# Kernel optimization log

Hardware: AMD Instinct MI355X
Metric: run time of the kernel (lower is better)

The kernel has to match this reference:

```python
"""Hybrid decoder trunk: DEPTH layers of parallel head groups (sliding-window GQA with attention sinks + HGRN2 gated linear recurrence) sharing one input and one output projection, followed by a SwiGLU FFN, with sandwich RMSNorm and gated per-layer input embeddings.

Inputs:  x (BATCH, SEQ, D_MODEL) f32, p (DEPTH, BATCH, SEQ, 256) f32, positions (BATCH, SEQ) int32, per-layer parameters stacked on a leading DEPTH axis.
Output:  (BATCH, SEQ, D_MODEL) residual stream after DEPTH layers.
"""
import jax, jax.numpy as jnp
from jax import lax
import numpy as np

D_MODEL = 2048
BATCH = 4
SEQ = 4096
DEPTH = 2

D_MIX = D_MODEL
ATTN_WIDTH = D_MIX // 2
HGRN_WIDTH = D_MIX - ATTN_WIDTH
HEAD_DIM = 64
N_Q_HEADS = ATTN_WIDTH // HEAD_DIM
N_KV_HEADS = 4
Q_PER_KV = N_Q_HEADS // N_KV_HEADS
WINDOW = 128
ATTN_BLOCK = WINDOW
ROPE_THETA = 10000.0
MASK_VALUE = -1e30
HGRN_EXPAND = 128
HGRN_HEADS = HGRN_WIDTH // HGRN_EXPAND
HGRN_VDIM = HGRN_WIDTH // HGRN_HEADS
HGRN_CHUNK = 64
D_FF = ((8 * D_MODEL // 3 + 255) // 256) * 256
D_PLE = 256
RMS_EPS = 1e-6
KV_WIDTH = N_KV_HEADS * HEAD_DIM
IN_SIZES = (ATTN_WIDTH, KV_WIDTH, KV_WIDTH, HGRN_WIDTH, HGRN_WIDTH, HGRN_WIDTH, HGRN_WIDTH)
SPLIT_POINTS = tuple(int(v) for v in np.cumsum(IN_SIZES)[:-1])
D_IN = sum(IN_SIZES)


def rms_norm(x, gain):
    xf = x.astype(jnp.float32)
    y = xf * lax.rsqrt(jnp.mean(xf * xf, axis=-1, keepdims=True) + RMS_EPS)
    return (y * gain.astype(jnp.float32)).astype(x.dtype)


def rope(x, positions):
    half = HEAD_DIM // 2
    inv_freq = ROPE_THETA ** (-jnp.arange(half, dtype=jnp.float32) / half)
    ang = positions.astype(jnp.float32)[..., None] * inv_freq
    cos = jnp.cos(ang)[:, :, None, :]
    sin = jnp.sin(ang)[:, :, None, :]
    xf = x.astype(jnp.float32)
    x1, x2 = xf[..., :half], xf[..., half:]
    out = jnp.concatenate([x1 * cos - x2 * sin, x2 * cos + x1 * sin], axis=-1)
    return out.astype(x.dtype)


def sliding_window_attention(q, k, v, sinks):
    B, S = q.shape[0], q.shape[1]
    nb = S // ATTN_BLOCK
    L = ATTN_BLOCK
    qb = q.reshape(B, nb, L, N_KV_HEADS, Q_PER_KV, HEAD_DIM)
    kb = k.reshape(B, nb, L, N_KV_HEADS, HEAD_DIM)
    vb = v.reshape(B, nb, L, N_KV_HEADS, HEAD_DIM)
    prev = lambda t: jnp.concatenate([jnp.zeros_like(t[:, :1]), t[:, :-1]], axis=1)
    kk = jnp.concatenate([prev(kb), kb], axis=2)
    vv = jnp.concatenate([prev(vb), vb], axis=2)
    scores = jnp.einsum('bnqhgd,bnkhd->bnhgqk', qb, kk,
                        preferred_element_type=jnp.float32) * (HEAD_DIM ** -0.5)
    qi = jnp.arange(L)[:, None] + L
    ki = jnp.arange(2 * L)[None, :]
    rel = qi - ki
    band = (rel >= 0) & (rel < WINDOW)
    valid = band[None] & ((jnp.arange(nb)[:, None, None] > 0) | (ki >= L)[None])
    scores = jnp.where(valid[None, :, None, None], scores, MASK_VALUE)
    sink = sinks.astype(jnp.float32).reshape(N_KV_HEADS, Q_PER_KV)[None, None, :, :, None, None]
    m = jnp.maximum(jnp.max(scores, axis=-1, keepdims=True), sink)
    e = jnp.exp(scores - m)
    probs = e / (jnp.sum(e, axis=-1, keepdims=True) + jnp.exp(sink - m))
    out = jnp.einsum('bnhgqk,bnkhd->bnqhgd', probs.astype(vv.dtype), vv)
    return out.reshape(B, S, N_Q_HEADS * HEAD_DIM)


def hgrn2_chunkwise(q, k, v, log_f):
    B, S = q.shape[0], q.shape[1]
    nc = S // HGRN_CHUNK
    C = HGRN_CHUNK

    def to_chunks(t):
        return t.astype(jnp.float32).reshape(B, nc, C, HGRN_HEADS, t.shape[-1]).transpose(1, 0, 3, 2, 4)

    qc, kc, vc, gc = to_chunks(q), to_chunks(k), to_chunks(v), to_chunks(log_f)
    causal = jnp.tril(jnp.ones((C, C), dtype=bool))

    def step(state, inp):
        q_, k_, v_, g_ = inp
        b = jnp.cumsum(g_, axis=2)
        diff = b[:, :, :, None, :] - b[:, :, None, :, :]
        decay = jnp.exp(jnp.where(causal[None, None, :, :, None], diff, MASK_VALUE))
        a = jnp.einsum('bhtk,bhsk,bhtsk->bhts', q_, k_, decay)
        o = jnp.einsum('bhts,bhsv->bhtv', a, v_) + \
            jnp.einsum('bhtk,bhkv->bhtv', q_ * jnp.exp(b), state)
        b_last = b[:, :, -1:, :]
        new_state = state * jnp.exp(b_last)[:, :, 0, :, None] + \
            jnp.einsum('bhsk,bhsv->bhkv', k_ * jnp.exp(b_last - b), v_)
        return new_state, o

    s0 = jnp.zeros((B, HGRN_HEADS, HGRN_EXPAND, HGRN_VDIM), jnp.float32)
    _, o = lax.scan(step, s0, (qc, kc, vc, gc))
    return o.transpose(1, 0, 3, 2, 4).reshape(B, S, HGRN_HEADS, HGRN_VDIM)


def hybrid_mixer(h, positions, w_in, sinks, lb, attn_gain, hgrn_gain, w_out):
    B, S = h.shape[0], h.shape[1]
    proj = h @ w_in
    q, k, v, hq, hf, hi, hg = jnp.split(proj, SPLIT_POINTS, axis=-1)
    q = rope(q.reshape(B, S, N_Q_HEADS, HEAD_DIM), positions)
    k = rope(k.reshape(B, S, N_KV_HEADS, HEAD_DIM), positions)
    v = v.reshape(B, S, N_KV_HEADS, HEAD_DIM)
    attn = rms_norm(sliding_window_attention(q, k, v, sinks), attn_gain)
    z = hf.astype(jnp.float32)
    lbf = lb.astype(jnp.float32)
    f = lbf + (1.0 - lbf) * jax.nn.sigmoid(z)
    log_f = jnp.log(f)
    k_in = (1.0 - lbf) * jax.nn.sigmoid(-z)
    hq_ = jax.nn.silu(hq.astype(jnp.float32))
    shp = (B, S, HGRN_HEADS, HGRN_EXPAND)
    o = hgrn2_chunkwise(hq_.reshape(shp), k_in.reshape(shp),
                        hi.reshape(B, S, HGRN_HEADS, HGRN_VDIM), log_f.reshape(shp))
    o = rms_norm(o, hgrn_gain.reshape(HGRN_HEADS, HGRN_VDIM)).reshape(B, S, HGRN_WIDTH)
    hgrn = (o * jax.nn.silu(hg.astype(jnp.float32))).astype(h.dtype)
    return jnp.concatenate([attn, hgrn], axis=-1) @ w_out


def setup_inputs(seed: int = 0) -> dict:
    key = jax.random.key(seed)
    ks = jax.random.split(key, 24)
    f32 = jnp.float32
    nrm = lambda k, shape, scale: jax.random.normal(k, shape, f32) * scale
    gain = lambda k, shape: 1.0 + 0.05 * jax.random.normal(k, shape, f32)
    offsets = jax.random.randint(ks[2], (BATCH, 1), 0, 1024, dtype=jnp.int32)
    positions = offsets + jnp.arange(SEQ, dtype=jnp.int32)[None, :]
    return {
        "x": nrm(ks[0], (BATCH, SEQ, D_MODEL), 1.0),
        "p": nrm(ks[1], (DEPTH, BATCH, SEQ, D_PLE), 1.0),
        "positions": positions,
        "w_in": nrm(ks[3], (DEPTH, D_MODEL, D_IN), D_MODEL ** -0.5),
        "attn_sinks": nrm(ks[4], (DEPTH, N_Q_HEADS), 1.0),
        "hgrn_lb_logits": nrm(ks[5], (DEPTH, HGRN_WIDTH), 0.5),
        "attn_out_gain": gain(ks[6], (DEPTH, ATTN_WIDTH)),
        "hgrn_out_gain": gain(ks[7], (DEPTH, HGRN_WIDTH)),
        "w_out": nrm(ks[8], (DEPTH, D_MIX, D_MODEL), D_MIX ** -0.5),
        "pre_mix_gain": gain(ks[9], (DEPTH, D_MODEL)),
        "post_mix_gain": gain(ks[10], (DEPTH, D_MODEL)),
        "pre_ffn_gain": gain(ks[11], (DEPTH, D_MODEL)),
        "post_ffn_gain": gain(ks[12], (DEPTH, D_MODEL)),
        "w_ffn_gate": nrm(ks[13], (DEPTH, D_MODEL, D_FF), D_MODEL ** -0.5),
        "w_ffn_up": nrm(ks[14], (DEPTH, D_MODEL, D_FF), D_MODEL ** -0.5),
        "w_ffn_down": nrm(ks[15], (DEPTH, D_FF, D_MODEL), D_FF ** -0.5),
        "ple_gain": gain(ks[16], (DEPTH, D_MODEL)),
        "w_ple_gate": nrm(ks[17], (DEPTH, D_MODEL, D_MODEL), D_MODEL ** -0.5),
        "w_ple_proj": nrm(ks[18], (DEPTH, D_PLE, D_MODEL), 0.5 * D_PLE ** -0.5),
    }


def reference(x, p, positions, w_in, attn_sinks, hgrn_lb_logits, attn_out_gain, hgrn_out_gain,
              w_out, pre_mix_gain, post_mix_gain, pre_ffn_gain, post_ffn_gain,
              w_ffn_gate, w_ffn_up, w_ffn_down, ple_gain, w_ple_gate, w_ple_proj):
    lb_soft = jax.nn.softmax(hgrn_lb_logits.astype(jnp.float32), axis=0)
    lower_bounds = jnp.cumsum(lb_soft, axis=0) - lb_soft[0:1]
    for i in range(DEPTH):
        h = rms_norm(x, pre_mix_gain[i])
        m = hybrid_mixer(h, positions, w_in[i], attn_sinks[i], lower_bounds[i],
                         attn_out_gain[i], hgrn_out_gain[i], w_out[i])
        x = x + rms_norm(m, post_mix_gain[i])
        h = rms_norm(x, pre_ffn_gain[i])
        f = (jax.nn.silu(h @ w_ffn_gate[i]) * (h @ w_ffn_up[i])) @ w_ffn_down[i]
        x = x + rms_norm(f, post_ffn_gain[i])
        gate = jax.nn.sigmoid(rms_norm(x, ple_gain[i]) @ w_ple_gate[i])
        x = x + (p[i] @ w_ple_proj[i]) * gate
    return x
```

## Files before the change

kernel.hip:

```cpp
#include <hip/hip_runtime.h>
#include <hip/hip_cooperative_groups.h>
#include <cstdio>
#include <cstdint>
namespace cg = cooperative_groups;

#ifndef PH
#define PH 63
#endif
#ifndef NAIVE_MIX
#define NAIVE_MIX 0
#endif

namespace pg8 {
#define PG8_LAS __attribute__((address_space(3)))
typedef unsigned short bf16_t;
typedef short bf16x8 __attribute__((ext_vector_type(8)));
typedef float f32x4 __attribute__((ext_vector_type(4)));
typedef unsigned u32x4 __attribute__((ext_vector_type(4)));
constexpr int BM = 256, BK = 64, HALF = 128, HTB = HALF * BK * 2, STAGE_BYTES = 8 * HTB, NXCD = 8, WGM = 8;

__host__ __device__ __forceinline__ int lds_byte(int r, int c) { const int st = (r >> 4) * 2 + (c >> 5), rr = r & 15, cc = c & 31, ob = rr * 64 + cc * 2; return st * 1024 + (ob ^ (((ob >> 9) & 1) << 5)); }
__host__ __device__ __forceinline__ void stage_rc(int b, int& R, int& C) { const int st = b / 1024, sb = b % 1024, swz = sb ^ (((sb >> 9) & 1) << 5); R = (st >> 1) * 16 + swz / 64; C = (st & 1) * 32 + (swz % 64) / 2; }
__host__ __device__ __forceinline__ int perm32(int rho) { const int n = rho >> 4, i = rho & 15; return 8 * (i >> 2) + 4 * n + (i & 3); }

struct Unit { int pm, pn; };
struct Gemm { const bf16_t* A; const bf16_t* Bt; int M, N, K; };

struct StaticOrder {
    int nM, nN, nwg, G, c;
    __host__ __device__ void init(int M, int N, int G_, int c_) { nM = M / BM; nN = N / BM; nwg = nM * nN; G = G_; c = c_; }
    __host__ __device__ bool next(int i, Unit& u) const {
        const long L = (long)i * G + c; if (L >= nwg) return false;
        int wgid = (int)L; { const int q = nwg / NXCD, r = nwg % NXCD, xcd = wgid % NXCD, off = wgid / NXCD; wgid = (xcd < r ? xcd * (q + 1) : r * (q + 1) + (xcd - r) * q) + off; }
        const int nig = WGM * nN, gid = wgid / nig, fm = gid * WGM, gsz = (nM - fm) < WGM ? (nM - fm) : WGM;
        u.pm = fm + ((wgid % nig) % gsz); u.pn = (wgid % nig) / gsz; return true;
    }
    __device__ __forceinline__ void a_ready(const Unit&) const {}
    __device__ __forceinline__ void done(const Unit&) const {}
};

__device__ __forceinline__ unsigned cvt_pk_bf16(float lo, float hi) { unsigned r; asm volatile("v_cvt_pk_bf16_f32 %0, %1, %2" : "=v"(r) : "v"(lo), "v"(hi)); return r; }

template <class Epi, class Sched, bool ALIGN_EPI = false, bool SP2 = false>
__device__ __forceinline__ void gemm_phase(PG8_LAS unsigned char* lds, const Gemm g, const Sched& S, const Epi& E, int tid_in) {
    int tid_ = tid_in; asm volatile("" : "+v"(tid_));
    const int tid = tid_, wid = __builtin_amdgcn_readfirstlane(tid >> 6), lane = tid & 63, wr = wid >> 2, wc = wid & 3, fr = lane & 15, fq = lane >> 4;
    const int K = g.K, nt = K / BK;
    unsigned voffA[2], voffB[2];
#pragma unroll
    for (int i = 0; i < 2; ++i) { int R, C; stage_rc(tid * 16 + i * 8192, R, C); const int Rb = Epi::PERM ? ((R & ~31) + perm32(R & 31)) : R;
        voffA[i] = (unsigned)(R * K + C) * 2u; voffB[i] = (unsigned)(Rb * K + C) * 2u; }
    const size_t kstep = (size_t)(BK * 2);
    const size_t hstep = (size_t)HALF * K * 2;
    const size_t tstep = 2 * hstep;
    const unsigned ldsw = (unsigned)wid * 1024u;
    const int aoff = lds_byte(wr * 64 + fr, fq * 8), boff = lds_byte(wc * 32 + fr, fq * 8);
#define PG8_SA(b, h) (((b) * 2 + (h)) * HTB)
#define PG8_SB(b, h) ((4 + (b) * 2 + (h)) * HTB)
#define PG8_STAGE(bufoff, gbase, voff) do { _Pragma("unroll") for (int _i = 0; _i < 2; ++_i) \
        __builtin_amdgcn_global_load_lds((const unsigned*)((const char*)(gbase) + (voff)[_i]), (PG8_LAS unsigned*)(lds + (bufoff) + ldsw + _i * 8192), 16, 0, 0); } while (0)
#define PG8_LDA(dst, b, h) do { _Pragma("unroll") for (int m = 0; m < 4; ++m) _Pragma("unroll") for (int k = 0; k < 2; ++k) dst[m][k] = *(const PG8_LAS bf16x8*)(lds + PG8_SA(b, h) + aoff + m * 2048 + k * 1024); } while (0)
#define PG8_LDB(dst, b, h) do { _Pragma("unroll") for (int n = 0; n < 2; ++n) _Pragma("unroll") for (int k = 0; k < 2; ++k) dst[n][k] = *(const PG8_LAS bf16x8*)(lds + PG8_SB(b, h) + boff + n * 2048 + k * 1024); } while (0)
#define PG8_MMA(ai, bj, At, Bt) do { __builtin_amdgcn_s_setprio(1); _Pragma("unroll") for (int m = 0; m < 4; ++m) _Pragma("unroll") for (int n = 0; n < 2; ++n) _Pragma("unroll") for (int k = 0; k < 2; ++k) \
        acc[ai][bj][m][n] = __builtin_amdgcn_mfma_f32_16x16x32_bf16(Bt[n][k], At[m][k], acc[ai][bj][m][n], 0, 0, 0); __builtin_amdgcn_s_setprio(0); } while (0)
#define PG8_WAIT_V(n) asm volatile("s_waitcnt vmcnt(" #n ")" ::: "memory")
#define PG8_WAIT_L(n) asm volatile("s_waitcnt lgkmcnt(" #n ")" ::: "memory")
#define PG8_BAR __builtin_amdgcn_s_barrier()
#define PG8_SCHED __builtin_amdgcn_sched_barrier(0)
    Unit cur, nxt; int ui = 0;
    if (!S.next(0, cur)) return;
    f32x4 acc[2][2][4][2];
#pragma unroll
    for (int a = 0; a < 2; ++a)
#pragma unroll
        for (int b = 0; b < 2; ++b)
#pragma unroll
            for (int m = 0; m < 4; ++m)
#pragma unroll
                for (int n = 0; n < 2; ++n) acc[a][b][m][n] = (f32x4){0.f, 0.f, 0.f, 0.f};
    bf16x8 At[4][2], B0[2][2], B1[2][2];
    const char* cA = (const char*)g.A + (size_t)cur.pm * tstep; const char* cB = (const char*)g.Bt + (size_t)cur.pn * tstep;
    S.a_ready(cur);
    if constexpr (SP2) {
        PG8_STAGE(PG8_SB(0, 0), cB, voffB); PG8_STAGE(PG8_SB(0, 1), cB + hstep, voffB); PG8_STAGE(PG8_SA(0, 0), cA, voffA); PG8_STAGE(PG8_SA(0, 1), cA + hstep, voffA);
        if (wr == 1) PG8_BAR;
        PG8_WAIT_V(2); PG8_BAR;
        PG8_STAGE(PG8_SB(1, 0), cB + kstep, voffB); PG8_STAGE(PG8_SA(1, 0), cA + kstep, voffA); PG8_STAGE(PG8_SB(1, 1), cB + hstep + kstep, voffB);
        PG8_WAIT_V(6); PG8_BAR;
    } else {
        PG8_STAGE(PG8_SB(0, 0), cB, voffB); PG8_STAGE(PG8_SA(0, 0), cA, voffA); PG8_STAGE(PG8_SB(0, 1), cB + hstep, voffB); PG8_STAGE(PG8_SA(0, 1), cA + hstep, voffA);
        if (wr == 1) PG8_BAR;
        PG8_WAIT_V(4); PG8_BAR;
        PG8_STAGE(PG8_SB(1, 0), cB + kstep, voffB); PG8_STAGE(PG8_SA(1, 0), cA + kstep, voffA); PG8_STAGE(PG8_SB(1, 1), cB + hstep + kstep, voffB);
        PG8_WAIT_V(6); PG8_BAR;
    }
    for (;;) {
        const bool has_next = S.next(ui + 1, nxt);
        const char* nA = has_next ? (const char*)g.A + (size_t)nxt.pm * tstep : cA; const char* nB = has_next ? (const char*)g.Bt + (size_t)nxt.pn * tstep : cB;
        for (int t = 0; t < nt; t += 2) {
            const bool last = (t == nt - 2);
            const char* a1 = cA + (size_t)(t + 1) * kstep;
            const char* a2 = last ? nA : cA + (size_t)(t + 2) * kstep; const char* b2 = last ? nB : cB + (size_t)(t + 2) * kstep;
            const char* a3 = a2 + kstep; const char* b3 = b2 + kstep;
            if (last && has_next) S.a_ready(nxt);
            if constexpr (Epi::MID) { if (t == E.kmid) { int l2 = lane; asm volatile("" : "+v"(l2)); E.mid(acc, cur, wr, wc, l2 & 15, l2 >> 4); } }
            if constexpr (SP2) {
            PG8_LDB(B0, 0, 0); PG8_LDB(B1, 0, 1); PG8_SCHED; PG8_LDA(At, 0, 0); PG8_STAGE(PG8_SA(1, 1), a1 + hstep, voffA);
            PG8_WAIT_V(8); PG8_WAIT_L(0); PG8_BAR; PG8_MMA(0, 0, At, B0); PG8_MMA(0, 1, At, B1); PG8_BAR; PG8_SCHED;
            PG8_LDA(At, 0, 1); PG8_STAGE(PG8_SB(0, 0), b2, voffB); PG8_STAGE(PG8_SB(0, 1), b2 + hstep, voffB); PG8_STAGE(PG8_SA(0, 0), a2, voffA);
            PG8_WAIT_V(8); PG8_WAIT_L(0); PG8_BAR; PG8_MMA(1, 0, At, B0); PG8_MMA(1, 1, At, B1); PG8_BAR; PG8_SCHED;
            PG8_LDB(B0, 1, 0); PG8_LDB(B1, 1, 1); PG8_SCHED; PG8_LDA(At, 1, 0); PG8_STAGE(PG8_SA(0, 1), a2 + hstep, voffA);
            PG8_WAIT_V(8); PG8_WAIT_L(0); PG8_BAR; PG8_MMA(0, 0, At, B0); PG8_MMA(0, 1, At, B1); PG8_BAR; PG8_SCHED;
            PG8_LDA(At, 1, 1); PG8_STAGE(PG8_SB(1, 0), b3, voffB); PG8_STAGE(PG8_SB(1, 1), b3 + hstep, voffB); PG8_STAGE(PG8_SA(1, 0), a3, voffA);
            PG8_WAIT_V(8); PG8_WAIT_L(0); PG8_BAR; PG8_MMA(1, 0, At, B0); PG8_MMA(1, 1, At, B1); PG8_BAR; PG8_SCHED;
            } else {
            PG8_LDB(B0, 0, 0); PG8_SCHED; PG8_LDA(At, 0, 0); PG8_STAGE(PG8_SA(1, 1), a1 + hstep, voffA);
            PG8_WAIT_L(8); PG8_BAR; PG8_WAIT_L(0); PG8_MMA(0, 0, At, B0); PG8_BAR; PG8_SCHED;
            PG8_LDB(B1, 0, 1); PG8_STAGE(PG8_SB(0, 0), b2, voffB);
            PG8_BAR; PG8_WAIT_L(0); PG8_MMA(0, 1, At, B1); PG8_BAR;
            PG8_LDA(At, 0, 1); PG8_STAGE(PG8_SA(0, 0), a2, voffA);
            PG8_BAR; PG8_WAIT_L(0); PG8_MMA(1, 0, At, B0); PG8_BAR; PG8_SCHED;
            PG8_STAGE(PG8_SB(0, 1), b2 + hstep, voffB);
            PG8_WAIT_V(6); PG8_BAR; PG8_MMA(1, 1, At, B1); PG8_BAR;
            PG8_LDB(B0, 1, 0); PG8_SCHED; PG8_LDA(At, 1, 0); PG8_STAGE(PG8_SA(0, 1), a2 + hstep, voffA);
            PG8_WAIT_L(8); PG8_BAR; PG8_WAIT_L(0); PG8_MMA(0, 0, At, B0); PG8_BAR; PG8_SCHED;
            PG8_LDB(B1, 1, 1); PG8_STAGE(PG8_SB(1, 0), b3, voffB);
            PG8_BAR; PG8_WAIT_L(0); PG8_MMA(0, 1, At, B1); PG8_BAR;
            PG8_LDA(At, 1, 1); PG8_STAGE(PG8_SA(1, 0), a3, voffA);
            PG8_BAR; PG8_WAIT_L(0); PG8_MMA(1, 0, At, B0); PG8_BAR; PG8_SCHED;
            PG8_STAGE(PG8_SB(1, 1), b3 + hstep, voffB);
            PG8_WAIT_V(6); PG8_BAR; PG8_MMA(1, 1, At, B1); PG8_BAR;
            }
        }
        if constexpr (ALIGN_EPI) { if (wr == 0) PG8_BAR; }
        { int l2 = lane; asm volatile("" : "+v"(l2)); E(acc, cur, wr, wc, l2 & 15, l2 >> 4); }
        if (!has_next) break;
#pragma unroll
        for (int a = 0; a < 2; ++a)
#pragma unroll
            for (int b = 0; b < 2; ++b)
#pragma unroll
                for (int m = 0; m < 4; ++m)
#pragma unroll
                    for (int n = 0; n < 2; ++n) acc[a][b][m][n] = (f32x4){0.f, 0.f, 0.f, 0.f};
        cur = nxt; cA = nA; cB = nB; ++ui;
        if constexpr (ALIGN_EPI) { if (wr == 1) PG8_BAR; }
    }
    PG8_WAIT_V(0);
    if constexpr (!ALIGN_EPI) { if (wr == 0) PG8_BAR; }
    PG8_BAR;
#undef PG8_SA
#undef PG8_SB
#undef PG8_STAGE
#undef PG8_LDA
#undef PG8_LDB
#undef PG8_MMA
#undef PG8_WAIT_V
#undef PG8_WAIT_L
#undef PG8_BAR
#undef PG8_SCHED
}
}

using pg8::bf16_t; using pg8::f32x4; using pg8::u32x4; using pg8::Unit; using pg8::cvt_pk_bf16;
#define LAS __attribute__((address_space(3)))
constexpr int NB = 4, SEQ = 4096, T = NB * SEQ, DM = 2048, DIN = 5632, DFF = 5632, DPLE = 256, DEPTH = 2;
constexpr float EPS = 1e-6f;
constexpr float LOG2E = 1.4426950408889634f;
constexpr float QSCALE = 0.125f * LOG2E;
constexpr int NWAVES = 8, NTHR = 512;
constexpr int LDS_BYTES = 147456;

constexpr size_t MiB = 1u << 20;
constexpr size_t WS_STAT = 0;
constexpr size_t WS_LBT = 768 * 1024;
constexpr size_t WS_BAR = 800 * 1024;
constexpr size_t WS_CS = 1 * MiB;
constexpr size_t WS_W = 5 * MiB;
constexpr size_t WL_IN = 0, WL_OUT = 22 * MiB, WL_GU = 30 * MiB, WL_DOWN = 74 * MiB, WL_PG = 96 * MiB, WL_PP = 104 * MiB, WL_SIZE = 105 * MiB;
constexpr size_t WS_PBF = 215 * MiB;
constexpr size_t WS_HA = 231 * MiB;
constexpr size_t WS_R = 295 * MiB;
constexpr size_t WS_QH = WS_R, WS_K = WS_R + 64 * MiB, WS_V = WS_R + 72 * MiB, WS_G = WS_R + 80 * MiB, WS_KIN = WS_R + 144 * MiB, WS_HI = WS_R + 176 * MiB, WS_HG = WS_R + 208 * MiB;
constexpr size_t WS_M = WS_G, WS_ACT = WS_R, WS_F = WS_R + 176 * MiB, WS_PP = WS_R;
constexpr size_t WS_DEC = WS_R + 240 * MiB;
constexpr size_t WS_END = WS_DEC + 1 * MiB;
enum { SQ_X = 0, SQ_A = 2, SQ_M = 4, SQ_2 = 6, SQ_F = 8, SQ_3 = 10 };

__constant__ double c_invf[32] = {1.0, 0.7498942093324559, 0.5623413251903491, 0.4216965034285822, 0.31622776601683794, 0.23713737056616552, 0.1778279410038923, 0.1333521432163324, 0.09999999999999999, 0.07498942093324558, 0.056234132519034905, 0.042169650342858224, 0.03162277660168379, 0.023713737056616554, 0.01778279410038923, 0.013335214321633239, 0.01, 0.007498942093324559, 0.005623413251903491, 0.004216965034285822, 0.0031622776601683794, 0.002371373705661655, 0.0017782794100389228, 0.0013335214321633238, 0.001, 0.0007498942093324559, 0.000562341325190349, 0.00042169650342858224, 0.00031622776601683794, 0.00023713737056616554, 0.0001778279410038923, 0.0001333521432163324};

__device__ __forceinline__ float bf2f(unsigned h) { return __uint_as_float(h << 16); }
__device__ __forceinline__ float bflo(unsigned w) { return __uint_as_float(w << 16); }
__device__ __forceinline__ float bfhi(unsigned w) { return __uint_as_float(w & 0xffff0000u); }
__device__ __forceinline__ unsigned f2bf(float f) { unsigned u = __float_as_uint(f); return (u + 0x7fffu + ((u >> 16) & 1u)) >> 16; }
__device__ __forceinline__ unsigned pk2(float lo, float hi) { return f2bf(lo) | (f2bf(hi) << 16); }
__device__ __forceinline__ float shx(float v, int lane, int m) { return __int_as_float(__builtin_amdgcn_ds_bpermute((lane ^ m) << 2, __float_as_int(v))); }
__device__ __forceinline__ float wave_sum(float v, int lane) {
#pragma unroll
    for (int o = 1; o < 64; o <<= 1) v += shx(v, lane, o);
    return v;
}
__device__ __forceinline__ float sigmoidf_(float z) { return 1.0f / (1.0f + __expf(-z)); }
__device__ __forceinline__ float siluf_(float z) { return z / (1.0f + __expf(-z)); }

struct EpiIn {
    static constexpr bool PERM = true, MID = false;
    int kmid;
    const float* ssqX; const float* cs; const float* lb;
    bf16_t* QH; bf16_t* Kb; bf16_t* Vb; float* G; bf16_t* KIN; bf16_t* HI; bf16_t* HG;
    __device__ __forceinline__ void mid(f32x4 (&acc)[2][2][4][2], const Unit& u, int wr, int wc, int fr, int fq) const {}
    __device__ __forceinline__ void operator()(const f32x4 (&acc)[2][2][4][2], const Unit& u, int wr, int wc, int fr, int fq) const {
        const int pn = u.pn;
#pragma unroll
        for (int ai = 0; ai < 2; ++ai)
#pragma unroll
            for (int m = 0; m < 4; ++m) {
                const int row = u.pm * 256 + ai * 128 + wr * 64 + m * 16 + fr;
                const float rs = rsqrtf(ssqX[row] * (1.0f / DM) + EPS);
                if (pn <= 4) {
                    const int d0 = 8 * fq;
                    const f32x4 c0 = *(const f32x4*)(cs + (size_t)row * 64 + d0), c1 = *(const f32x4*)(cs + (size_t)row * 64 + d0 + 4);
                    const f32x4 s0 = *(const f32x4*)(cs + (size_t)row * 64 + 32 + d0), s1 = *(const f32x4*)(cs + (size_t)row * 64 + 32 + d0 + 4);
                    const float sc = (pn < 4) ? rs * QSCALE : rs;
                    const f32x4 a0 = acc[ai][0][m][0] * sc, a1 = acc[ai][0][m][1] * sc, b0 = acc[ai][1][m][0] * sc, b1 = acc[ai][1][m][1] * sc;
                    const f32x4 o10 = a0 * c0 - b0 * s0, o11 = a1 * c1 - b1 * s1, o20 = b0 * c0 + a0 * s0, o21 = b1 * c1 + a1 * s1;
                    u32x4 w1, w2;
                    w1.x = cvt_pk_bf16(o10[0], o10[1]); w1.y = cvt_pk_bf16(o10[2], o10[3]); w1.z = cvt_pk_bf16(o11[0], o11[1]); w1.w = cvt_pk_bf16(o11[2], o11[3]);
                    w2.x = cvt_pk_bf16(o20[0], o20[1]); w2.y = cvt_pk_bf16(o20[2], o20[3]); w2.z = cvt_pk_bf16(o21[0], o21[1]); w2.w = cvt_pk_bf16(o21[2], o21[3]);
                    bf16_t* dst = (pn < 4) ? (QH + (size_t)row * 2048 + (pn * 4 + wc) * 64 + d0) : (Kb + (size_t)row * 256 + wc * 64 + d0);
                    *(u32x4*)dst = w1; *(u32x4*)(dst + 32) = w2;
                } else {
#pragma unroll
                    for (int bj = 0; bj < 2; ++bj) {
                        const int cl = bj * 128 + wc * 32 + 8 * fq;
                        f32x4 v0 = acc[ai][bj][m][0] * rs, v1 = acc[ai][bj][m][1] * rs;
                        if (pn == 5) {
                            u32x4 w; w.x = cvt_pk_bf16(v0[0], v0[1]); w.y = cvt_pk_bf16(v0[2], v0[3]); w.z = cvt_pk_bf16(v1[0], v1[1]); w.w = cvt_pk_bf16(v1[2], v1[3]);
                            *(u32x4*)(Vb + (size_t)row * 256 + cl) = w;
                        } else if (pn < 10) {
                            const int c = (pn - 6) * 256 + cl;
#pragma unroll
                            for (int j = 0; j < 4; ++j) { v0[j] = siluf_(v0[j]); v1[j] = siluf_(v1[j]); }
                            u32x4 w; w.x = cvt_pk_bf16(v0[0], v0[1]); w.y = cvt_pk_bf16(v0[2], v0[3]); w.z = cvt_pk_bf16(v1[0], v1[1]); w.w = cvt_pk_bf16(v1[2], v1[3]);
                            *(u32x4*)(QH + (size_t)row * 2048 + 1024 + c) = w;
                        } else if (pn < 14) {
                            const int c = (pn - 10) * 256 + cl;
                            const f32x4 l0 = *(const f32x4*)(lb + c), l1 = *(const f32x4*)(lb + c + 4);
                            f32x4 g0, g1, k0, k1;
#pragma unroll
                            for (int j = 0; j < 4; ++j) {
                                { const float z = fminf(fmaxf(v0[j], -30.f), 30.f), e = __expf(-z), sg = 1.0f / (1.0f + e), om = 1.0f - l0[j]; g0[j] = __logf(l0[j] + om * sg); k0[j] = om * e * sg; }
                                { const float z = fminf(fmaxf(v1[j], -30.f), 30.f), e = __expf(-z), sg = 1.0f / (1.0f + e), om = 1.0f - l1[j]; g1[j] = __logf(l1[j] + om * sg); k1[j] = om * e * sg; }
                            }
                            *(f32x4*)(G + (size_t)row * 1024 + c) = g0; *(f32x4*)(G + (size_t)row * 1024 + c + 4) = g1;
                            u32x4 w; w.x = cvt_pk_bf16(k0[0], k0[1]); w.y = cvt_pk_bf16(k0[2], k0[3]); w.z = cvt_pk_bf16(k1[0], k1[1]); w.w = cvt_pk_bf16(k1[2], k1[3]);
                            *(u32x4*)(KIN + (size_t)row * 1024 + c) = w;
                        } else if (pn < 18) {
                            const int c = (pn - 14) * 256 + cl;
                            u32x4 w; w.x = cvt_pk_bf16(v0[0], v0[1]); w.y = cvt_pk_bf16(v0[2], v0[3]); w.z = cvt_pk_bf16(v1[0], v1[1]); w.w = cvt_pk_bf16(v1[2], v1[3]);
                            *(u32x4*)(HI + (size_t)row * 1024 + c) = w;
                        } else {
                            const int c = (pn - 18) * 256 + cl;
#pragma unroll
                            for (int j = 0; j < 4; ++j) { v0[j] = siluf_(v0[j]); v1[j] = siluf_(v1[j]); }
                            u32x4 w; w.x = cvt_pk_bf16(v0[0], v0[1]); w.y = cvt_pk_bf16(v0[2], v0[3]); w.z = cvt_pk_bf16(v1[0], v1[1]); w.w = cvt_pk_bf16(v1[2], v1[3]);
                            *(u32x4*)(HG + (size_t)row * 1024 + c) = w;
                        }
                    }
                }
                asm volatile("" ::: "memory");
            }
    }
};

template <bool MIDS> struct EpiRowSsq {
    static constexpr bool PERM = true, MID = MIDS;
    int kmid;
    bf16_t* O; float* ssq; const float* ssqA;
    __device__ __forceinline__ void mid(f32x4 (&acc)[2][2][4][2], const Unit& u, int wr, int wc, int fr, int fq) const {
#pragma unroll
        for (int ai = 0; ai < 2; ++ai)
#pragma unroll
            for (int m = 0; m < 4; ++m) {
                const int row = u.pm * 256 + ai * 128 + wr * 64 + m * 16 + fr;
                const float s = rsqrtf(ssqA[row] * (1.0f / 1024.0f) + EPS);
#pragma unroll
                for (int bj = 0; bj < 2; ++bj)
#pragma unroll
                    for (int n = 0; n < 2; ++n) acc[ai][bj][m][n] = acc[ai][bj][m][n] * s;
            }
    }
    __device__ __forceinline__ void operator()(const f32x4 (&acc)[2][2][4][2], const Unit& u, int wr, int wc, int fr, int fq) const {
#pragma unroll
        for (int ai = 0; ai < 2; ++ai)
#pragma unroll
            for (int m = 0; m < 4; ++m) {
                const int row = u.pm * 256 + ai * 128 + wr * 64 + m * 16 + fr;
                float q = 0.f;
#pragma unroll
                for (int bj = 0; bj < 2; ++bj) {
                    const f32x4 v0 = acc[ai][bj][m][0], v1 = acc[ai][bj][m][1];
                    q += (v0[0] * v0[0] + v0[1] * v0[1]) + (v0[2] * v0[2] + v0[3] * v0[3]) + (v1[0] * v1[0] + v1[1] * v1[1]) + (v1[2] * v1[2] + v1[3] * v1[3]);
                    u32x4 w; w.x = cvt_pk_bf16(v0[0], v0[1]); w.y = cvt_pk_bf16(v0[2], v0[3]); w.z = cvt_pk_bf16(v1[0], v1[1]); w.w = cvt_pk_bf16(v1[2], v1[3]);
                    *(u32x4*)(O + (size_t)row * 2048 + u.pn * 256 + bj * 128 + wc * 32 + 8 * fq) = w;
                }
                q += shx(q, fq * 16 + fr, 16); q += shx(q, fq * 16 + fr, 32);
                if (fq == 0) atomicAdd(ssq + row, q);
                asm volatile("" ::: "memory");
            }
    }
};

struct EpiGU {
    static constexpr bool PERM = true, MID = false;
    int kmid;
    const float* ssq2; bf16_t* ACT;
    __device__ __forceinline__ void mid(f32x4 (&acc)[2][2][4][2], const Unit& u, int wr, int wc, int fr, int fq) const {}
    __device__ __forceinline__ void operator()(const f32x4 (&acc)[2][2][4][2], const Unit& u, int wr, int wc, int fr, int fq) const {
#pragma unroll
        for (int ai = 0; ai < 2; ++ai)
#pragma unroll
            for (int m = 0; m < 4; ++m) {
                const int row = u.pm * 256 + ai * 128 + wr * 64 + m * 16 + fr;
                const float rs = rsqrtf(ssq2[row] * (1.0f / DM) + EPS);
                f32x4 o0, o1;
#pragma unroll
                for (int j = 0; j < 4; ++j) {
                    const float g0 = acc[ai][0][m][0][j] * rs, u0 = acc[ai][1][m][0][j] * rs, g1 = acc[ai][0][m][1][j] * rs, u1 = acc[ai][1][m][1][j] * rs;
                    o0[j] = siluf_(g0) * u0; o1[j] = siluf_(g1) * u1;
                }
                u32x4 w; w.x = cvt_pk_bf16(o0[0], o0[1]); w.y = cvt_pk_bf16(o0[2], o0[3]); w.z = cvt_pk_bf16(o1[0], o1[1]); w.w = cvt_pk_bf16(o1[2], o1[3]);
                *(u32x4*)(ACT + (size_t)row * DFF + u.pn * 128 + wc * 32 + 8 * fq) = w;
                asm volatile("" ::: "memory");
            }
    }
};

struct EpiPlain {
    static constexpr bool PERM = true, MID = false;
    int kmid;
    bf16_t* O;
    __device__ __forceinline__ void mid(f32x4 (&acc)[2][2][4][2], const Unit& u, int wr, int wc, int fr, int fq) const {}
    __device__ __forceinline__ void operator()(const f32x4 (&acc)[2][2][4][2], const Unit& u, int wr, int wc, int fr, int fq) const {
#pragma unroll
        for (int ai = 0; ai < 2; ++ai)
#pragma unroll
            for (int m = 0; m < 4; ++m) {
                const int row = u.pm * 256 + ai * 128 + wr * 64 + m * 16 + fr;
#pragma unroll
                for (int bj = 0; bj < 2; ++bj) {
                    const f32x4 v0 = acc[ai][bj][m][0], v1 = acc[ai][bj][m][1];
                    u32x4 w; w.x = cvt_pk_bf16(v0[0], v0[1]); w.y = cvt_pk_bf16(v0[2], v0[3]); w.z = cvt_pk_bf16(v1[0], v1[1]); w.w = cvt_pk_bf16(v1[2], v1[3]);
                    *(u32x4*)(O + (size_t)row * 2048 + u.pn * 256 + bj * 128 + wc * 32 + 8 * fq) = w;
                }
                asm volatile("" ::: "memory");
            }
    }
};

struct EpiPle {
    static constexpr bool PERM = true, MID = false;
    int kmid;
    const float* ssq3; const bf16_t* PP; float* X; bf16_t* HA; float* ssqN; int has_next;
    __device__ __forceinline__ void mid(f32x4 (&acc)[2][2][4][2], const Unit& u, int wr, int wc, int fr, int fq) const {}
    __device__ __forceinline__ void operator()(const f32x4 (&acc)[2][2][4][2], const Unit& u, int wr, int wc, int fr, int fq) const {
#pragma unroll
        for (int ai = 0; ai < 2; ++ai)
#pragma unroll
            for (int m = 0; m < 4; ++m) {
                const int row = u.pm * 256 + ai * 128 + wr * 64 + m * 16 + fr;
                const float rs = rsqrtf(ssq3[row] * (1.0f / DM) + EPS);
                float q = 0.f;
#pragma unroll
                for (int bj = 0; bj < 2; ++bj) {
                    const size_t off = (size_t)row * 2048 + u.pn * 256 + bj * 128 + wc * 32 + 8 * fq;
                    const u32x4 pw = *(const u32x4*)(PP + off);
                    f32x4 x0 = *(const f32x4*)(X + off), x1 = *(const f32x4*)(X + off + 4);
                    const f32x4 v0 = acc[ai][bj][m][0] * rs, v1 = acc[ai][bj][m][1] * rs;
                    x0[0] += bflo(pw.x) * sigmoidf_(v0[0]); x0[1] += bfhi(pw.x) * sigmoidf_(v0[1]); x0[2] += bflo(pw.y) * sigmoidf_(v0[2]); x0[3] += bfhi(pw.y) * sigmoidf_(v0[3]);
                    x1[0] += bflo(pw.z) * sigmoidf_(v1[0]); x1[1] += bfhi(pw.z) * sigmoidf_(v1[1]); x1[2] += bflo(pw.w) * sigmoidf_(v1[2]); x1[3] += bfhi(pw.w) * sigmoidf_(v1[3]);
                    *(f32x4*)(X + off) = x0; *(f32x4*)(X + off + 4) = x1;
                    if (has_next) {
                        q += (x0[0] * x0[0] + x0[1] * x0[1]) + (x0[2] * x0[2] + x0[3] * x0[3]) + (x1[0] * x1[0] + x1[1] * x1[1]) + (x1[2] * x1[2] + x1[3] * x1[3]);
                        u32x4 w; w.x = cvt_pk_bf16(x0[0], x0[1]); w.y = cvt_pk_bf16(x0[2], x0[3]); w.z = cvt_pk_bf16(x1[0], x1[1]); w.w = cvt_pk_bf16(x1[2], x1[3]);
                        *(u32x4*)(HA + off) = w;
                    }
                }
                if (has_next) { q += shx(q, fq * 16 + fr, 16); q += shx(q, fq * 16 + fr, 32); if (fq == 0) atomicAdd(ssqN + row, q); }
                asm volatile("" ::: "memory");
            }
    }
};

__device__ __forceinline__ void tr_item(const float* W, int ldw, int K, int k0, int n0, bf16_t* WT, int prow0, const float* gain, LAS float* scr, int lane) {
#pragma unroll 8
    for (int i = 0; i < 32; ++i) { const int kk = 2 * i + (lane >> 5); float w = W[(size_t)(k0 + kk) * ldw + n0 + (lane & 31)]; if (gain) w *= gain[k0 + kk]; scr[kk * 33 + (lane & 31)] = w; }
    asm volatile("s_waitcnt lgkmcnt(0)" ::: "memory");
    const int c = lane & 7;
#pragma unroll
    for (int j = 0; j < 4; ++j) { const int n = (lane >> 3) + 8 * j; const LAS float* s = scr + (8 * c) * 33 + n;
        u32x4 o; o.x = pk2(s[0 * 33], s[1 * 33]); o.y = pk2(s[2 * 33], s[3 * 33]); o.z = pk2(s[4 * 33], s[5 * 33]); o.w = pk2(s[6 * 33], s[7 * 33]);
        *(u32x4*)(WT + (size_t)(prow0 + n) * K + k0 + 8 * c) = o; }
    asm volatile("s_waitcnt lgkmcnt(0)" ::: "memory");
}

struct Args { const void* in[19]; float* out; unsigned char* ws; };

__device__ __forceinline__ void row_phase(const float* xsrc, float* xdst, const bf16_t* Mb, const float* ssqIn, const float* gain, bf16_t* HA, float* ssqOut, int gw, int ngw, int lane) {
    for (int row = gw; row < T; row += ngw) {
        const float rm = rsqrtf(ssqIn[row] * (1.0f / DM) + EPS);
        float ss = 0.f;
#pragma unroll
        for (int j = 0; j < 4; ++j) {
            const int c = j * 512 + lane * 8; const size_t off = (size_t)row * 2048 + c;
            const u32x4 mv = *(const u32x4*)(Mb + off);
            f32x4 x0 = *(const f32x4*)(xsrc + off), x1 = *(const f32x4*)(xsrc + off + 4);
            const f32x4 g0 = *(const f32x4*)(gain + c), g1 = *(const f32x4*)(gain + c + 4);
            x0[0] += bflo(mv.x) * rm * g0[0]; x0[1] += bfhi(mv.x) * rm * g0[1]; x0[2] += bflo(mv.y) * rm * g0[2]; x0[3] += bfhi(mv.y) * rm * g0[3];
            x1[0] += bflo(mv.z) * rm * g1[0]; x1[1] += bfhi(mv.z) * rm * g1[1]; x1[2] += bflo(mv.w) * rm * g1[2]; x1[3] += bfhi(mv.w) * rm * g1[3];
            *(f32x4*)(xdst + off) = x0; *(f32x4*)(xdst + off + 4) = x1;
            u32x4 w; w.x = pk2(x0[0], x0[1]); w.y = pk2(x0[2], x0[3]); w.z = pk2(x1[0], x1[1]); w.w = pk2(x1[2], x1[3]);
            *(u32x4*)(HA + off) = w;
            ss += (x0[0] * x0[0] + x0[1] * x0[1]) + (x0[2] * x0[2] + x0[3] * x0[3]) + (x1[0] * x1[0] + x1[1] * x1[1]) + (x1[2] * x1[2] + x1[3] * x1[3]);
        }
        ss = wave_sum(ss, lane);
        if (lane == 0) ssqOut[row] = ss;
    }
}

__device__ __forceinline__ void attn_naive(bf16_t* QH, const bf16_t* Kb, const bf16_t* Vb, const float* sinks, float* ssqA, int gtid, int nthr) {
    for (int item = gtid; item < T * 16; item += nthr) {
        const int head = item / T, row = item % T, b = row / SEQ, t = row % SEQ, hk = head >> 2;
        float q[64], acc[64];
        const u32x4* qp = (const u32x4*)(QH + (size_t)row * 2048 + head * 64);
#pragma unroll
        for (int c = 0; c < 8; ++c) { const u32x4 w = qp[c]; q[8 * c] = bflo(w.x); q[8 * c + 1] = bfhi(w.x); q[8 * c + 2] = bflo(w.y); q[8 * c + 3] = bfhi(w.y); q[8 * c + 4] = bflo(w.z); q[8 * c + 5] = bfhi(w.z); q[8 * c + 6] = bflo(w.w); q[8 * c + 7] = bfhi(w.w); }
#pragma unroll
        for (int d = 0; d < 64; ++d) acc[d] = 0.f;
        float mx = sinks[head] * LOG2E, l = 1.0f;
        const int j0 = t - 127 < 0 ? 0 : t - 127;
        for (int j = j0; j <= t; ++j) {
            const size_t kr = (size_t)(b * SEQ + j) * 256 + hk * 64;
            const u32x4* kp = (const u32x4*)(Kb + kr);
            float s = 0.f;
#pragma unroll
            for (int c = 0; c < 8; ++c) { const u32x4 w = kp[c]; s += q[8 * c] * bflo(w.x) + q[8 * c + 1] * bfhi(w.x) + q[8 * c + 2] * bflo(w.y) + q[8 * c + 3] * bfhi(w.y) + q[8 * c + 4] * bflo(w.z) + q[8 * c + 5] * bfhi(w.z) + q[8 * c + 6] * bflo(w.w) + q[8 * c + 7] * bfhi(w.w); }
            if (s > mx) { const float cf = exp2f(mx - s); l *= cf;
#pragma unroll
                for (int d = 0; d < 64; ++d) acc[d] *= cf;
                mx = s; }
            const float p = exp2f(s - mx); l += p;
            const u32x4* vp = (const u32x4*)(Vb + kr);
#pragma unroll
            for (int c = 0; c < 8; ++c) { const u32x4 w = vp[c]; acc[8 * c] += p * bflo(w.x); acc[8 * c + 1] += p * bfhi(w.x); acc[8 * c + 2] += p * bflo(w.y); acc[8 * c + 3] += p * bfhi(w.y); acc[8 * c + 4] += p * bflo(w.z); acc[8 * c + 5] += p * bfhi(w.z); acc[8 * c + 6] += p * bflo(w.w); acc[8 * c + 7] += p * bfhi(w.w); }
        }
        const float il = 1.0f / l; float ss = 0.f;
        u32x4* op = (u32x4*)(QH + (size_t)row * 2048 + head * 64);
#pragma unroll
        for (int c = 0; c < 8; ++c) {
            float o[8];
#pragma unroll
            for (int e = 0; e < 8; ++e) { o[e] = acc[8 * c + e] * il; ss += o[e] * o[e]; }
            u32x4 w; w.x = pk2(o[0], o[1]); w.y = pk2(o[2], o[3]); w.z = pk2(o[4], o[5]); w.w = pk2(o[6], o[7]); op[c] = w;
        }
        atomicAdd(ssqA + row, ss);
    }
}

__device__ __forceinline__ void hgrn_naive(const bf16_t* QH, const bf16_t* KIN, const float* G, const bf16_t* HI, float* tmpO, int item, int lane) {
    const int bh = item >> 1, b = bh >> 3, h = bh & 7, v = (item & 1) * 64 + lane;
    float S[128];
#pragma unroll
    for (int k = 0; k < 128; ++k) S[k] = 0.f;
    int z = 0; asm volatile("v_mov_b32 %0, 0" : "=v"(z));
    for (int t = 0; t < SEQ; ++t) {
        const size_t row = (size_t)b * SEQ + t;
        const float vv = bf2f(HI[row * 1024 + h * 128 + v]);
        const u32x4* qp = (const u32x4*)(QH + row * 2048 + 1024 + h * 128 + z);
        const u32x4* kp = (const u32x4*)(KIN + row * 1024 + h * 128 + z);
        const f32x4* gp = (const f32x4*)(G + row * 1024 + h * 128 + z);
        float o = 0.f;
#pragma unroll
        for (int c = 0; c < 16; ++c) {
            const u32x4 qw = qp[c], kw = kp[c]; const f32x4 g0 = gp[2 * c], g1 = gp[2 * c + 1];
            const float qq[8] = {bflo(qw.x), bfhi(qw.x), bflo(qw.y), bfhi(qw.y), bflo(qw.z), bfhi(qw.z), bflo(qw.w), bfhi(qw.w)};
            const float kk[8] = {bflo(kw.x), bfhi(kw.x), bflo(kw.y), bfhi(kw.y), bflo(kw.z), bfhi(kw.z), bflo(kw.w), bfhi(kw.w)};
            const float gg[8] = {g0[0], g0[1], g0[2], g0[3], g1[0], g1[1], g1[2], g1[3]};
#pragma unroll
            for (int e = 0; e < 8; ++e) { const float f = __expf(gg[e]); S[8 * c + e] = f * S[8 * c + e] + kk[e] * vv; o += S[8 * c + e] * qq[e]; }
        }
        tmpO[row * 1024 + h * 128 + v] = o;
    }
}
__device__ __forceinline__ void hgrn_norm_naive(const float* tmpO, const bf16_t* HG, bf16_t* QH, int gw, int ngw, int lane) {
    for (int row = gw; row < T; row += ngw) {
        const size_t off = (size_t)row * 1024 + lane * 16;
        f32x4 o[4]; float ss = 0.f;
#pragma unroll
        for (int j = 0; j < 4; ++j) { o[j] = *(const f32x4*)(tmpO + off + 4 * j); ss += (o[j][0] * o[j][0] + o[j][1] * o[j][1]) + (o[j][2] * o[j][2] + o[j][3] * o[j][3]); }
        ss += shx(ss, lane, 1); ss += shx(ss, lane, 2); ss += shx(ss, lane, 4);
        const float r = rsqrtf(ss * (1.0f / 128.0f) + EPS);
        const u32x4 g0 = *(const u32x4*)(HG + off), g1 = *(const u32x4*)(HG + off + 8);
        u32x4 w0, w1;
        w0.x = pk2(o[0][0] * r * bflo(g0.x), o[0][1] * r * bfhi(g0.x)); w0.y = pk2(o[0][2] * r * bflo(g0.y), o[0][3] * r * bfhi(g0.y));
        w0.z = pk2(o[1][0] * r * bflo(g0.z), o[1][1] * r * bfhi(g0.z)); w0.w = pk2(o[1][2] * r * bflo(g0.w), o[1][3] * r * bfhi(g0.w));
        w1.x = pk2(o[2][0] * r * bflo(g1.x), o[2][1] * r * bfhi(g1.x)); w1.y = pk2(o[2][2] * r * bflo(g1.y), o[2][3] * r * bfhi(g1.y));
        w1.z = pk2(o[3][0] * r * bflo(g1.z), o[3][1] * r * bfhi(g1.z)); w1.w = pk2(o[3][2] * r * bflo(g1.w), o[3][3] * r * bfhi(g1.w));
        bf16_t* dst = QH + (size_t)row * 2048 + 1024 + lane * 16;
        *(u32x4*)dst = w0; *(u32x4*)(dst + 8) = w1;
    }
}


typedef float f32x16 __attribute__((ext_vector_type(16)));
typedef short bf16x8 __attribute__((ext_vector_type(8)));
typedef unsigned u32x2 __attribute__((ext_vector_type(2)));
__device__ __forceinline__ int crow(int r, int hi) { return (r & 3) + 8 * (r >> 2) + 4 * hi; }
__device__ __forceinline__ bf16x8 pack8(float a0, float a1, float a2, float a3, float a4, float a5, float a6, float a7) {
    u32x4 w; w.x = cvt_pk_bf16(a0, a1); w.y = cvt_pk_bf16(a2, a3); w.z = cvt_pk_bf16(a4, a5); w.w = cvt_pk_bf16(a6, a7); return __builtin_bit_cast(bf16x8, w);
}
constexpr int AT_KSTR = 144, AT_VSTR = 528, AT_VOFF = 256 * AT_KSTR;

__device__ __forceinline__ void attn_unit(LAS unsigned char* lds, bf16_t* QH, const bf16_t* Kb, const bf16_t* Vb, const float* sinks, float* ssqA, int unit, int tid, int lane, int wave) {
    const int hk = unit & 3, n = (unit >> 2) & 31, b = unit >> 7;
    const long rowbase = (long)b * SEQ + n * 128 - 128;
    LAS unsigned char* Ks = lds; LAS unsigned char* Vt = lds + AT_VOFF;
#pragma unroll
    for (int i = 0; i < 4; ++i) {
        const int row = (tid >> 3) + 64 * i; u32x4 v = (u32x4){0u, 0u, 0u, 0u};
        if (n > 0 || row >= 128) v = *(const u32x4*)(Kb + (rowbase + row) * 256 + hk * 64 + (tid & 7) * 8);
        *(LAS u32x4*)(Ks + row * AT_KSTR + (tid & 7) * 16) = v;
    }
#pragma unroll
    for (int i = 0; i < 4; ++i) {
        const int key = lane + 64 * i; u32x4 v = (u32x4){0u, 0u, 0u, 0u};
        if (n > 0 || key >= 128) v = *(const u32x4*)(Vb + (rowbase + key) * 256 + hk * 64 + wave * 8);
        LAS unsigned short* vp = (LAS unsigned short*)(Vt + (wave * 8) * AT_VSTR + key * 2);
        vp[0 * 264] = (unsigned short)(v.x & 0xffffu); vp[1 * 264] = (unsigned short)(v.x >> 16); vp[2 * 264] = (unsigned short)(v.y & 0xffffu); vp[3 * 264] = (unsigned short)(v.y >> 16);
        vp[4 * 264] = (unsigned short)(v.z & 0xffffu); vp[5 * 264] = (unsigned short)(v.z >> 16); vp[6 * 264] = (unsigned short)(v.w & 0xffffu); vp[7 * 264] = (unsigned short)(v.w >> 16);
    }
    __syncthreads();
    const int g = wave >> 1, qh = wave & 1, head = hk * 4 + g, r = lane & 31, h = lane >> 5;
    const float sink2 = sinks[head] * LOG2E;
    for (int qt = 0; qt < 2; ++qt) {
        const int t0 = 64 * qh + 32 * qt, t = t0 + r;
        const size_t qrow = (size_t)b * SEQ + n * 128 + t;
        bf16_t* qp = QH + qrow * 2048 + head * 64;
        bf16x8 qf[4];
#pragma unroll
        for (int s4 = 0; s4 < 4; ++s4) qf[s4] = *(const bf16x8*)(qp + 16 * s4 + 8 * h);
        f32x16 S[5];
#pragma unroll
        for (int jt = 0; jt < 5; ++jt) {
            const int kb = t0 + 32 * jt;
            f32x16 a = {};
#pragma unroll
            for (int s4 = 0; s4 < 4; ++s4) { const bf16x8 kf = *(const LAS bf16x8*)(Ks + (kb + r) * AT_KSTR + (16 * s4 + 8 * h) * 2); a = __builtin_amdgcn_mfma_f32_32x32x16_bf16(kf, qf[s4], a, 0, 0, 0); }
            S[jt] = a;
        }
        float mx = sink2;
#pragma unroll
        for (int jt = 0; jt < 5; ++jt)
#pragma unroll
            for (int rg = 0; rg < 16; ++rg) {
                const int ki = t0 + 32 * jt + crow(rg, h);
                const bool ok = (ki > t) && (ki <= t + 128) && (n > 0 || ki >= 128);
                const float v = ok ? S[jt][rg] : -1e30f; S[jt][rg] = v; mx = fmaxf(mx, v);
            }
        mx = fmaxf(mx, shx(mx, lane, 32));
        float l = 0.f;
#pragma unroll
        for (int jt = 0; jt < 5; ++jt)
#pragma unroll
            for (int rg = 0; rg < 16; ++rg) { const float p = __builtin_amdgcn_exp2f(S[jt][rg] - mx); S[jt][rg] = p; l += p; }
        l += shx(l, lane, 32);
        l += __builtin_amdgcn_exp2f(sink2 - mx);
        f32x16 O[2]; O[0] = (f32x16){}; O[1] = (f32x16){};
#pragma unroll
        for (int jt = 0; jt < 5; ++jt)
#pragma unroll
            for (int sp = 0; sp < 2; ++sp) {
                const bf16x8 pf = pack8(S[jt][8 * sp], S[jt][8 * sp + 1], S[jt][8 * sp + 2], S[jt][8 * sp + 3], S[jt][8 * sp + 4], S[jt][8 * sp + 5], S[jt][8 * sp + 6], S[jt][8 * sp + 7]);
                const int kk = t0 + 32 * jt + 16 * sp + 4 * h;
#pragma unroll
                for (int dt = 0; dt < 2; ++dt) {
                    const LAS unsigned char* vrow = Vt + (32 * dt + r) * AT_VSTR + kk * 2;
                    const u32x2 lo = *(const LAS u32x2*)vrow, hi2 = *(const LAS u32x2*)(vrow + 16);
                    u32x4 w; w.x = lo.x; w.y = lo.y; w.z = hi2.x; w.w = hi2.y;
                    O[dt] = __builtin_amdgcn_mfma_f32_32x32x16_bf16(__builtin_bit_cast(bf16x8, w), pf, O[dt], 0, 0, 0);
                }
            }
        const float il = 1.0f / l; float ss = 0.f;
#pragma unroll
        for (int dt = 0; dt < 2; ++dt)
#pragma unroll
            for (int gp = 0; gp < 4; ++gp) {
                const float o0 = O[dt][4 * gp] * il, o1 = O[dt][4 * gp + 1] * il, o2 = O[dt][4 * gp + 2] * il, o3 = O[dt][4 * gp + 3] * il;
                ss += (o0 * o0 + o1 * o1) + (o2 * o2 + o3 * o3);
                u32x2 w; w.x = cvt_pk_bf16(o0, o1); w.y = cvt_pk_bf16(o2, o3);
                *(u32x2*)(qp + 32 * dt + 8 * gp + 4 * h) = w;
            }
        ss += shx(ss, lane, 32);
        if (h == 0) atomicAdd(ssqA + qrow, ss);
    }
    __syncthreads();
}

constexpr int HG_STR = 144;
__device__ __forceinline__ void hgrn_h1_unit(LAS unsigned char* lds, const bf16_t* KIN, const float* G, const bf16_t* HI, bf16_t* SB, float* DEC, int unit, int tid, int lane, int wave) {
    const int c = unit & 63, bh = unit >> 6, b = bh >> 3, h = bh & 7;
    const size_t row0 = (size_t)b * SEQ + c * 64;
    LAS unsigned char* Kt = lds;
    LAS unsigned char* Vt = lds + 128 * HG_STR;
    LAS float* tot = (LAS float*)(lds + 2 * 128 * HG_STR);
    const int k = tid & 127, sg = tid >> 7;
    float bl[16]; float run = 0.f;
#pragma unroll
    for (int i = 0; i < 16; ++i) { run += G[(row0 + sg * 16 + i) * 1024 + h * 128 + k]; bl[i] = run; }
    tot[sg * 128 + k] = run;
    float kv[16], vv[16];
#pragma unroll
    for (int i = 0; i < 16; ++i) { kv[i] = bf2f(KIN[(row0 + sg * 16 + i) * 1024 + h * 128 + k]); vv[i] = bf2f(HI[(row0 + sg * 16 + i) * 1024 + h * 128 + k]); }
    __syncthreads();
    const float t0 = tot[k], t1 = tot[128 + k], t2 = tot[256 + k], t3 = tot[384 + k];
    const float blast = (t0 + t1) + (t2 + t3);
    const float off = (sg > 0 ? t0 : 0.f) + (sg > 1 ? t1 : 0.f) + (sg > 2 ? t2 : 0.f);
    if (sg == 0) DEC[(size_t)unit * 128 + k] = __expf(blast);
    float kt[16];
#pragma unroll
    for (int i = 0; i < 16; ++i) kt[i] = kv[i] * __expf(blast - (bl[i] + off));
    {
        u32x4 w0, w1;
        w0.x = pk2(kt[0], kt[1]); w0.y = pk2(kt[2], kt[3]); w0.z = pk2(kt[4], kt[5]); w0.w = pk2(kt[6], kt[7]);
        w1.x = pk2(kt[8], kt[9]); w1.y = pk2(kt[10], kt[11]); w1.z = pk2(kt[12], kt[13]); w1.w = pk2(kt[14], kt[15]);
        *(LAS u32x4*)(Kt + k * HG_STR + sg * 32) = w0; *(LAS u32x4*)(Kt + k * HG_STR + sg * 32 + 16) = w1;
        w0.x = pk2(vv[0], vv[1]); w0.y = pk2(vv[2], vv[3]); w0.z = pk2(vv[4], vv[5]); w0.w = pk2(vv[6], vv[7]);
        w1.x = pk2(vv[8], vv[9]); w1.y = pk2(vv[10], vv[11]); w1.z = pk2(vv[12], vv[13]); w1.w = pk2(vv[14], vv[15]);
        *(LAS u32x4*)(Vt + k * HG_STR + sg * 32) = w0; *(LAS u32x4*)(Vt + k * HG_STR + sg * 32 + 16) = w1;
    }
    __syncthreads();
    const int vt = wave >> 1, kt0 = (wave & 1) * 2, r = lane & 31, hh = lane >> 5;
    f32x16 acc0 = {}, acc1 = {};
#pragma unroll
    for (int st = 0; st < 4; ++st) {
        const bf16x8 af = *(const LAS bf16x8*)(Vt + (32 * vt + r) * HG_STR + (16 * st + 8 * hh) * 2);
        const bf16x8 b0 = *(const LAS bf16x8*)(Kt + (32 * kt0 + r) * HG_STR + (16 * st + 8 * hh) * 2);
        const bf16x8 b1 = *(const LAS bf16x8*)(Kt + (32 * (kt0 + 1) + r) * HG_STR + (16 * st + 8 * hh) * 2);
        acc0 = __builtin_amdgcn_mfma_f32_32x32x16_bf16(af, b0, acc0, 0, 0, 0);
        acc1 = __builtin_amdgcn_mfma_f32_32x32x16_bf16(af, b1, acc1, 0, 0, 0);
    }
    bf16_t* sb = SB + (size_t)unit * 16384;
#pragma unroll
    for (int rg = 0; rg < 16; ++rg) {
        const int v = 32 * vt + crow(rg, hh);
        sb[v * 128 + 32 * kt0 + r] = (bf16_t)f2bf(acc0[rg]);
        sb[v * 128 + 32 * (kt0 + 1) + r] = (bf16_t)f2bf(acc1[rg]);
    }
    __syncthreads();
}

__device__ __forceinline__ void hgrn_scan(bf16_t* SB, const float* DEC, int gtid, int nthr) {
    for (int item = gtid; item < 32 * 128 * 32; item += nthr) {
        const int kq = item & 31, v = (item >> 5) & 127, bh = item >> 12;
        f32x4 st = (f32x4){0.f, 0.f, 0.f, 0.f};
        u32x2* p = (u32x2*)(SB + ((size_t)bh * 64 * 128 + v) * 128 + kq * 4);
        const f32x4* dp = (const f32x4*)(DEC + (size_t)bh * 64 * 128 + kq * 4);
#pragma unroll 8
        for (int c = 0; c < 64; ++c) {
            const u32x2 d = p[(size_t)c * 16384 / 4]; const f32x4 dc = dp[c * 32];
            u32x2 o; o.x = cvt_pk_bf16(st[0], st[1]); o.y = cvt_pk_bf16(st[2], st[3]);
            p[(size_t)c * 16384 / 4] = o;
            st[0] = dc[0] * st[0] + bflo(d.x); st[1] = dc[1] * st[1] + bfhi(d.x); st[2] = dc[2] * st[2] + bflo(d.y); st[3] = dc[3] * st[3] + bfhi(d.y);
        }
    }
}

constexpr int H3_BSTR = 528, H3_QSTR = 272, H3_B_OFF = 0, H3_Q_OFF = 64 * H3_BSTR, H3_K_OFF = H3_Q_OFF + 64 * H3_QSTR, H3_V_OFF = H3_K_OFF + 64 * H3_QSTR, H3_T_OFF = H3_V_OFF + 128 * HG_STR, H3_O_OFF = H3_T_OFF + 2048;
__device__ __forceinline__ void hgrn_h3_unit(LAS unsigned char* lds, bf16_t* QH, const bf16_t* KIN, const float* G, const bf16_t* HI, const bf16_t* HG, const bf16_t* SB, int unit, int tid, int lane, int wave) {
    const int c = unit & 63, bh = unit >> 6, b = bh >> 3, h = bh & 7;
    const size_t row0 = (size_t)b * SEQ + c * 64;
    LAS unsigned char* Bl = lds + H3_B_OFF;
    LAS unsigned char* Qs = lds + H3_Q_OFF;
    LAS unsigned char* Ks = lds + H3_K_OFF;
    LAS unsigned char* Vt = lds + H3_V_OFF;
    LAS float* tot = (LAS float*)(lds + H3_T_OFF);
    LAS float* osq = (LAS float*)(lds + H3_O_OFF);
    {
        const int k = tid & 127, sg = tid >> 7;
        float bl[16]; float run = 0.f;
#pragma unroll
        for (int i = 0; i < 16; ++i) { run += G[(row0 + sg * 16 + i) * 1024 + h * 128 + k]; bl[i] = run; }
        tot[sg * 128 + k] = run;
        float vv[16];
#pragma unroll
        for (int i = 0; i < 16; ++i) vv[i] = bf2f(HI[(row0 + sg * 16 + i) * 1024 + h * 128 + k]);
        u32x4 w0, w1;
        w0.x = pk2(vv[0], vv[1]); w0.y = pk2(vv[2], vv[3]); w0.z = pk2(vv[4], vv[5]); w0.w = pk2(vv[6], vv[7]);
        w1.x = pk2(vv[8], vv[9]); w1.y = pk2(vv[10], vv[11]); w1.z = pk2(vv[12], vv[13]); w1.w = pk2(vv[14], vv[15]);
        *(LAS u32x4*)(Vt + k * HG_STR + sg * 32) = w0; *(LAS u32x4*)(Vt + k * HG_STR + sg * 32 + 16) = w1;
#pragma unroll
        for (int i = 0; i < 2; ++i) {
            const int idx = tid + 512 * i, rr = idx >> 4, ch = idx & 15;
            *(LAS u32x4*)(Qs + rr * H3_QSTR + ch * 16) = *(const u32x4*)(QH + (row0 + rr) * 2048 + 1024 + h * 128 + ch * 8);
            *(LAS u32x4*)(Ks + rr * H3_QSTR + ch * 16) = *(const u32x4*)(KIN + (row0 + rr) * 1024 + h * 128 + ch * 8);
        }
        __syncthreads();
        const float t0 = tot[k], t1 = tot[128 + k], t2 = tot[256 + k];
        const float off = (sg > 0 ? t0 : 0.f) + (sg > 1 ? t1 : 0.f) + (sg > 2 ? t2 : 0.f);
#pragma unroll
        for (int i = 0; i < 16; ++i) *(LAS float*)(Bl + (sg * 16 + i) * H3_BSTR + k * 4) = bl[i] + off;
        __syncthreads();
    }
    const int i4 = wave & 3, vh = wave >> 2, fr = lane & 15, hh = lane >> 4;
    const int tq = 16 * i4 + fr;
    bf16x8 qhat[4], qtil[4];
#pragma unroll
    for (int ks = 0; ks < 4; ++ks) {
        const int k0 = 32 * ks + 8 * hh;
        const u32x4 qw = *(const LAS u32x4*)(Qs + tq * H3_QSTR + k0 * 2);
        const f32x4 b0 = *(const LAS f32x4*)(Bl + tq * H3_BSTR + k0 * 4), b1 = *(const LAS f32x4*)(Bl + tq * H3_BSTR + k0 * 4 + 16);
        f32x4 r0 = (f32x4){0.f, 0.f, 0.f, 0.f}, r1 = r0;
        if (i4 > 0) { r0 = *(const LAS f32x4*)(Bl + (16 * i4 - 1) * H3_BSTR + k0 * 4); r1 = *(const LAS f32x4*)(Bl + (16 * i4 - 1) * H3_BSTR + k0 * 4 + 16); }
        const float q[8] = {bflo(qw.x), bfhi(qw.x), bflo(qw.y), bfhi(qw.y), bflo(qw.z), bfhi(qw.z), bflo(qw.w), bfhi(qw.w)};
        const float bb[8] = {b0[0], b0[1], b0[2], b0[3], b1[0], b1[1], b1[2], b1[3]};
        const float rf[8] = {r0[0], r0[1], r0[2], r0[3], r1[0], r1[1], r1[2], r1[3]};
        float a[8], t8[8];
#pragma unroll
        for (int e = 0; e < 8; ++e) { a[e] = q[e] * __expf(bb[e] - rf[e]); t8[e] = q[e] * __expf(bb[e]); }
        qhat[ks] = pack8(a[0], a[1], a[2], a[3], a[4], a[5], a[6], a[7]);
        qtil[ks] = pack8(t8[0], t8[1], t8[2], t8[3], t8[4], t8[5], t8[6], t8[7]);
    }
    f32x4 at[4];
#pragma unroll
    for (int j = 0; j < 4; ++j) {
        at[j] = (f32x4){0.f, 0.f, 0.f, 0.f};
        if (j <= i4) {
            const int sr = 16 * j + fr;
#pragma unroll
            for (int ks = 0; ks < 4; ++ks) {
                const int k0 = 32 * ks + 8 * hh;
                const u32x4 kw = *(const LAS u32x4*)(Ks + sr * H3_QSTR + k0 * 2);
                const f32x4 b0 = *(const LAS f32x4*)(Bl + sr * H3_BSTR + k0 * 4), b1 = *(const LAS f32x4*)(Bl + sr * H3_BSTR + k0 * 4 + 16);
                f32x4 r0 = (f32x4){0.f, 0.f, 0.f, 0.f}, r1 = r0;
                if (i4 > 0) { r0 = *(const LAS f32x4*)(Bl + (16 * i4 - 1) * H3_BSTR + k0 * 4); r1 = *(const LAS f32x4*)(Bl + (16 * i4 - 1) * H3_BSTR + k0 * 4 + 16); }
                const float kk[8] = {bflo(kw.x), bfhi(kw.x), bflo(kw.y), bfhi(kw.y), bflo(kw.z), bfhi(kw.z), bflo(kw.w), bfhi(kw.w)};
                const float bb[8] = {b0[0], b0[1], b0[2], b0[3], b1[0], b1[1], b1[2], b1[3]};
                const float rf[8] = {r0[0], r0[1], r0[2], r0[3], r1[0], r1[1], r1[2], r1[3]};
                float a[8];
#pragma unroll
                for (int e = 0; e < 8; ++e) a[e] = kk[e] * __expf(fminf(rf[e] - bb[e], 80.f));
                const bf16x8 kf = pack8(a[0], a[1], a[2], a[3], a[4], a[5], a[6], a[7]);
                at[j] = __builtin_amdgcn_mfma_f32_16x16x32_bf16(kf, qhat[ks], at[j], 0, 0, 0);
            }
            if (j == i4) {
#pragma unroll
                for (int rg = 0; rg < 4; ++rg) if (4 * hh + rg > fr) at[j][rg] = 0.f;
            }
        }
    }
    f32x4 o[4];
#pragma unroll
    for (int vt = 0; vt < 4; ++vt) o[vt] = (f32x4){0.f, 0.f, 0.f, 0.f};
#pragma unroll
    for (int p = 0; p < 2; ++p) {
        if (2 * p <= i4) {
            const bf16x8 pf = pack8(at[2 * p][0], at[2 * p][1], at[2 * p][2], at[2 * p][3], at[2 * p + 1][0], at[2 * p + 1][1], at[2 * p + 1][2], at[2 * p + 1][3]);
#pragma unroll
            for (int vt = 0; vt < 4; ++vt) {
                const LAS unsigned char* vrow = Vt + (64 * vh + 16 * vt + fr) * HG_STR;
                const u32x2 lo = *(const LAS u32x2*)(vrow + (32 * p + 4 * hh) * 2), hi2 = *(const LAS u32x2*)(vrow + (32 * p + 16 + 4 * hh) * 2);
                u32x4 w; w.x = lo.x; w.y = lo.y; w.z = hi2.x; w.w = hi2.y;
                o[vt] = __builtin_amdgcn_mfma_f32_16x16x32_bf16(__builtin_bit_cast(bf16x8, w), pf, o[vt], 0, 0, 0);
            }
        }
    }
    {
        const bf16_t* sb = SB + (size_t)unit * 16384;
#pragma unroll
        for (int vt = 0; vt < 4; ++vt)
#pragma unroll
            for (int ks = 0; ks < 4; ++ks) {
                const bf16x8 sf = *(const bf16x8*)(sb + (64 * vh + 16 * vt + fr) * 128 + 32 * ks + 8 * hh);
                o[vt] = __builtin_amdgcn_mfma_f32_16x16x32_bf16(sf, qtil[ks], o[vt], 0, 0, 0);
            }
    }
    float ss = 0.f;
#pragma unroll
    for (int vt = 0; vt < 4; ++vt) ss += (o[vt][0] * o[vt][0] + o[vt][1] * o[vt][1]) + (o[vt][2] * o[vt][2] + o[vt][3] * o[vt][3]);
    ss += shx(ss, lane, 16); ss += shx(ss, lane, 32);
    if (hh == 0) osq[vh * 64 + tq] = ss;
    __syncthreads();
    const float rn = rsqrtf((osq[tq] + osq[64 + tq]) * (1.0f / 128.0f) + EPS);
#pragma unroll
    for (int vt = 0; vt < 4; ++vt) {
        const int v = 64 * vh + 16 * vt + 4 * hh;
        const u32x2 gw = *(const u32x2*)(HG + (row0 + tq) * 1024 + h * 128 + v);
        u32x2 w; w.x = cvt_pk_bf16(o[vt][0] * rn * bflo(gw.x), o[vt][1] * rn * bfhi(gw.x)); w.y = cvt_pk_bf16(o[vt][2] * rn * bflo(gw.y), o[vt][3] * rn * bfhi(gw.y));
        *(u32x2*)(QH + (row0 + tq) * 2048 + 1024 + h * 128 + v) = w;
    }
    __syncthreads();
}


#define XB_TMO      128
#define XB_XCNT(j)  (256  + 64 * (j))
#define XB_XSUB(j)  (1280 + 64 * (j))
#define XB_XGEN(j)  (2304 + 64 * (j))
#define XB_TOP      3328
#define XB_TOPGEN   3392
#define XCD_BAR_WORDS 3456
#define XB_SPIN_CAP (1u << 22)
__device__ __forceinline__ unsigned xb_ld(unsigned* p)              { return __hip_atomic_load(p, __ATOMIC_RELAXED, __HIP_MEMORY_SCOPE_AGENT); }
__device__ __forceinline__ unsigned xb_add(unsigned* p, unsigned v) { return __hip_atomic_fetch_add(p, v, __ATOMIC_RELAXED, __HIP_MEMORY_SCOPE_AGENT); }
__device__ __forceinline__ unsigned xb_xcc_id() { return (unsigned)__builtin_amdgcn_s_getreg((3 << 11) | 20) & 0xFu; }
#define XB_SPIN(cond, bar) do { unsigned _sp = 0; while (cond) { __builtin_amdgcn_s_sleep(1); \
    if ((++_sp & 255u) == 0u) { if (xb_ld(&(bar)[XB_TMO])) break; if (_sp > XB_SPIN_CAP) { atomicAdd(&(bar)[XB_TMO], 1u); break; } } } } while (0)
struct XcdBarrier { unsigned* bar; unsigned x; volatile LAS unsigned* st; };
__device__ __forceinline__ XcdBarrier xcd_barrier_post(unsigned* bar, volatile LAS unsigned* st) {
    XcdBarrier b; b.bar = bar; b.x = xb_xcc_id(); b.st = st;
    if (threadIdx.x == 0) (void)xb_add(&bar[XB_XCNT(b.x)], 1u);
    return b;
}
__device__ __forceinline__ void xcd_barrier_complete(unsigned* bar, unsigned x, unsigned& nloc, unsigned& nx) {
    const unsigned G = gridDim.x * gridDim.y * gridDim.z;
    unsigned sum, cnt, mine, sp = 0u;
    for (;;) {
        sum = 0u; cnt = 0u; mine = 0u;
#pragma unroll
        for (unsigned j = 0; j < 16; ++j) { const unsigned c = xb_ld(&bar[XB_XCNT(j)]); sum += c; cnt += (c > 0u) ? 1u : 0u; mine = (j == x) ? c : mine; }
        if (sum == G) break;
        __builtin_amdgcn_s_sleep(1);
        if ((++sp & 255u) == 0u) { if (xb_ld(&bar[XB_TMO])) break; if (sp > XB_SPIN_CAP) { atomicAdd(&bar[XB_TMO], 1u); break; } }
    }
    nloc = mine > 0u ? mine : 1u; nx = cnt > 0u ? cnt : 1u;
}
__device__ __forceinline__ void xcd_barrier(const XcdBarrier& b) {
    asm volatile("s_waitcnt vmcnt(0)" ::: "memory");
    __syncthreads();
    if (threadIdx.x == 0) {
        unsigned* bar = b.bar;
        __builtin_amdgcn_s_waitcnt(0);
        unsigned nloc = b.st[0], nx = b.st[1];
        if (nloc == 0u) { xcd_barrier_complete(bar, b.x, nloc, nx); b.st[0] = nloc; b.st[1] = nx; }
        const unsigned old = xb_add(&bar[XB_XSUB(b.x)], 1u);
        const unsigned gen = old / nloc;
        if (old + 1u == (gen + 1u) * nloc) {
            __builtin_amdgcn_fence(__ATOMIC_RELEASE, "agent");
            asm volatile("s_waitcnt vmcnt(0)" ::: "memory");
            const unsigned og = xb_add(&bar[XB_TOP], 1u);
            const unsigned tg = og / nx;
            if (og + 1u == (tg + 1u) * nx) xb_add(&bar[XB_TOPGEN], 1u);
            else XB_SPIN(xb_ld(&bar[XB_TOPGEN]) == tg, bar);
            __builtin_amdgcn_fence(__ATOMIC_ACQUIRE, "agent");
            xb_add(&bar[XB_XGEN(b.x)], 1u);
            asm volatile("s_waitcnt vmcnt(0)" ::: "memory");
        } else {
            XB_SPIN(xb_ld(&bar[XB_XGEN(b.x)]) == gen, bar);
            __builtin_amdgcn_fence(__ATOMIC_ACQUIRE, "agent");
            asm volatile("s_waitcnt vmcnt(0)" ::: "memory");
        }
    }
    __syncthreads();
}

__global__ void __launch_bounds__(NTHR, 2) fwd_megakernel(Args args) {
    extern __shared__ __attribute__((aligned(16))) unsigned char lds_raw[];
    LAS unsigned char* lds = (LAS unsigned char*)lds_raw;
    cg::grid_group grid = cg::this_grid();
    const int G = gridDim.x, bx = blockIdx.x, ngw = G * NWAVES, nthr = G * NTHR;
    const int wave = __builtin_amdgcn_readfirstlane((int)threadIdx.x >> 6);
#define PHASE_IDS() int lane_; asm volatile("v_mbcnt_lo_u32_b32 %0, -1, 0\n\tv_mbcnt_hi_u32_b32 %0, -1, %0" : "=v"(lane_)); const int lane = lane_, tid = wave * 64 + lane, gw = bx * NWAVES + wave, gtid = bx * NTHR + tid; (void)gw; (void)gtid
    unsigned char* ws = args.ws;
    const float* x_in = (const float*)args.in[0]; const float* p_in = (const float*)args.in[1]; const int* pos = (const int*)args.in[2];
    const float* w_in = (const float*)args.in[3]; const float* sinks = (const float*)args.in[4]; const float* lb_logits = (const float*)args.in[5];
    const float* attn_gain = (const float*)args.in[6]; const float* hgrn_gain = (const float*)args.in[7]; const float* w_out = (const float*)args.in[8];
    const float* pre_mix = (const float*)args.in[9]; const float* post_mix = (const float*)args.in[10]; const float* pre_ffn = (const float*)args.in[11]; const float* post_ffn = (const float*)args.in[12];
    const float* w_gate = (const float*)args.in[13]; const float* w_up = (const float*)args.in[14]; const float* w_down = (const float*)args.in[15];
    const float* ple_gain = (const float*)args.in[16]; const float* w_pg = (const float*)args.in[17]; const float* w_pp = (const float*)args.in[18];
    float* out = args.out;
    float* stat = (float*)(ws + WS_STAT); float* lbt = (float*)(ws + WS_LBT); float* cs = (float*)(ws + WS_CS);
    bf16_t* PBF = (bf16_t*)(ws + WS_PBF); bf16_t* HA = (bf16_t*)(ws + WS_HA); float* tmpO = (float*)(ws + WS_HA);
    bf16_t* QH = (bf16_t*)(ws + WS_QH); bf16_t* Kb = (bf16_t*)(ws + WS_K); bf16_t* Vb = (bf16_t*)(ws + WS_V); float* Gb = (float*)(ws + WS_G);
    bf16_t* KIN = (bf16_t*)(ws + WS_KIN); bf16_t* HI = (bf16_t*)(ws + WS_HI); bf16_t* HG = (bf16_t*)(ws + WS_HG);
    bf16_t* SBuf = (bf16_t*)(ws + WS_HA); float* DEC = (float*)(ws + WS_DEC);
    bf16_t* Mb = (bf16_t*)(ws + WS_M); bf16_t* ACT = (bf16_t*)(ws + WS_ACT); bf16_t* Fb = (bf16_t*)(ws + WS_F); bf16_t* PP = (bf16_t*)(ws + WS_PP);

    volatile LAS unsigned* xst = (volatile LAS unsigned*)(lds + 131072 + 64);
    unsigned* barw = (unsigned*)(ws + WS_BAR);
    if (threadIdx.x < 2) xst[threadIdx.x] = 0u;
    if (bx == 0) for (int i = threadIdx.x; i < 3456; i += NTHR) barw[i] = 0u;
    __syncthreads();
    {
        PHASE_IDS();
        LAS float* scr = (LAS float*)(lds + wave * 16384);
        constexpr int I_IN = 32 * 176, I_OUT = 32 * 64, I_G = 32 * 176, I_D = 88 * 64, I_PG = 32 * 64, I_PP = 4 * 64;
        constexpr int I_L = I_IN + I_OUT + 2 * I_G + I_D + I_PG + I_PP;
        for (int it = gw; it < DEPTH * I_L; it += ngw) {
            const int l = it / I_L; int r = it % I_L;
            unsigned char* wl = ws + WS_W + (size_t)l * WL_SIZE;
            if (r < I_IN) {
                const int kb = r / 176, nb = r % 176, n0 = nb * 32, pn = n0 >> 8; int prow0 = n0;
                if (pn <= 4) { const int lc = n0 & 255; prow0 = (pn << 8) + 128 * ((lc >> 5) & 1) + 32 * ((lc >> 6) & 3); }
                tr_item(w_in + (size_t)l * DM * DIN, DIN, DM, kb * 64, n0, (bf16_t*)(wl + WL_IN), prow0, pre_mix + l * DM, scr, lane); continue; }
            r -= I_IN;
            if (r < I_OUT) {
                const int kb = r / 64, nb = r % 64; const int k0 = kb * 64;
                const float* gp = (k0 < 1024) ? (attn_gain + l * 1024) : (hgrn_gain + l * 1024 - 1024);
                tr_item(w_out + (size_t)l * DM * DM, DM, DM, k0, nb * 32, (bf16_t*)(wl + WL_OUT), nb * 32, gp, scr, lane); continue; }
            r -= I_OUT;
            if (r < 2 * I_G) {
                const int up = r >= I_G; if (up) r -= I_G;
                const int kb = r / 176, nb = r % 176, n0 = nb * 32; const int prow0 = 256 * (n0 >> 7) + (n0 & 127) + (up ? 128 : 0);
                tr_item((up ? w_up : w_gate) + (size_t)l * DM * DFF, DFF, DM, kb * 64, n0, (bf16_t*)(wl + WL_GU), prow0, pre_ffn + l * DM, scr, lane); continue; }
            r -= 2 * I_G;
            if (r < I_D) { const int kb = r / 64, nb = r % 64;
                tr_item(w_down + (size_t)l * DFF * DM, DM, DFF, kb * 64, nb * 32, (bf16_t*)(wl + WL_DOWN), nb * 32, nullptr, scr, lane); continue; }
            r -= I_D;
            if (r < I_PG) { const int kb = r / 64, nb = r % 64;
                tr_item(w_pg + (size_t)l * DM * DM, DM, DM, kb * 64, nb * 32, (bf16_t*)(wl + WL_PG), nb * 32, ple_gain + l * DM, scr, lane); continue; }
            r -= I_PG;
            { const int kb = r / 64, nb = r % 64;
                tr_item(w_pp + (size_t)l * DPLE * DM, DM, DPLE, kb * 64, nb * 32, (bf16_t*)(wl + WL_PP), nb * 32, nullptr, scr, lane); }
        }
        for (int i = gtid; i < 11 * T; i += nthr) stat[T + i] = 0.f;
        for (int i = gtid; i < 1024; i += nthr) {
            const float l0 = lb_logits[i], l1 = lb_logits[1024 + i];
            lbt[i] = 0.f; lbt[1024 + i] = 1.0f / (1.0f + expf(l0 - l1));
        }
        for (int i = gtid; i < T * 32; i += nthr) {
            const int row = i >> 5, d = i & 31;
            const double rev = (double)pos[row] * c_invf[d] * 0.15915494309189535;
            const float fr = (float)(rev - rint(rev));
            cs[(size_t)row * 64 + d] = __builtin_amdgcn_cosf(fr); cs[(size_t)row * 64 + 32 + d] = __builtin_amdgcn_sinf(fr);
        }
        for (int i = gtid; i < DEPTH * T * DPLE / 8; i += nthr) {
            const f32x4 a = *(const f32x4*)(p_in + (size_t)i * 8), b = *(const f32x4*)(p_in + (size_t)i * 8 + 4);
            u32x4 w; w.x = pk2(a[0], a[1]); w.y = pk2(a[2], a[3]); w.z = pk2(b[0], b[1]); w.w = pk2(b[2], b[3]);
            *(u32x4*)(PBF + (size_t)i * 8) = w;
        }
    }
    { PHASE_IDS();
    for (int row = gw; row < T; row += ngw) {
        float ss = 0.f;
#pragma unroll
        for (int j = 0; j < 4; ++j) {
            const int c = j * 512 + lane * 8; const size_t off = (size_t)row * 2048 + c;
            const f32x4 x0 = *(const f32x4*)(x_in + off), x1 = *(const f32x4*)(x_in + off + 4);
            u32x4 w; w.x = pk2(x0[0], x0[1]); w.y = pk2(x0[2], x0[3]); w.z = pk2(x1[0], x1[1]); w.w = pk2(x1[2], x1[3]);
            *(u32x4*)(HA + off) = w;
            ss += (x0[0] * x0[0] + x0[1] * x0[1]) + (x0[2] * x0[2] + x0[3] * x0[3]) + (x1[0] * x1[0] + x1[1] * x1[1]) + (x1[2] * x1[2] + x1[3] * x1[3]);
        }
        ss = wave_sum(ss, lane);
        if (lane == 0) stat[(SQ_X + 0) * T + row] = ss;
    } }
    grid.sync();
    const XcdBarrier xbar = xcd_barrier_post(barw, xst);
#define GSYNC() xcd_barrier(xbar)

    for (int l = 0; l < DEPTH; ++l) {
        unsigned char* wl = ws + WS_W + (size_t)l * WL_SIZE;
        float* ssqX = stat + (SQ_X + l) * T; float* ssqA = stat + (SQ_A + l) * T; float* ssqM = stat + (SQ_M + l) * T;
        float* ssq2 = stat + (SQ_2 + l) * T; float* ssqF = stat + (SQ_F + l) * T; float* ssq3 = stat + (SQ_3 + l) * T;
        {
            PHASE_IDS(); pg8::Gemm g{l == 0 ? HA : (const bf16_t*)(ws + WS_W + (size_t)(l - 1) * WL_SIZE), (const bf16_t*)(wl + WL_IN), T, DIN, DM}; pg8::StaticOrder S; S.init(T, DIN, G, bx);
            EpiIn E{0, ssqX, cs, lbt + l * 1024, QH, Kb, Vb, Gb, KIN, HI, HG};
            if (PH & 1) pg8::gemm_phase<EpiIn, pg8::StaticOrder, true, true>(lds, g, S, E, tid);
        }
        GSYNC();
#if !NAIVE_MIX
        { PHASE_IDS();
          for (int u = bx; u < 512; u += G) attn_unit(lds, QH, Kb, Vb, sinks + l * 16, ssqA, u, tid, lane, wave);
          for (int u = bx; u < 2048; u += G) hgrn_h1_unit(lds, KIN, Gb, HI, SBuf, DEC, u, tid, lane, wave); }
        GSYNC();
        { PHASE_IDS(); hgrn_scan(SBuf, DEC, gtid, nthr); }
        GSYNC();
        { PHASE_IDS();
          for (int u = bx; u < 2048; u += G) hgrn_h3_unit(lds, QH, KIN, Gb, HI, HG, SBuf, u, tid, lane, wave); }
        GSYNC();
#else
        { PHASE_IDS();
        if (bx < 64 && wave == 0) hgrn_naive(QH, KIN, Gb, HI, tmpO, bx, lane);
        attn_naive(QH, Kb, Vb, sinks + l * 16, ssqA, gtid, nthr); }
        GSYNC();
        { PHASE_IDS(); hgrn_norm_naive(tmpO, HG, QH, gw, ngw, lane); }
        GSYNC();
#endif
        {
            PHASE_IDS(); pg8::Gemm g{QH, (const bf16_t*)(wl + WL_OUT), T, DM, DM}; pg8::StaticOrder S; S.init(T, DM, G, bx);
            EpiRowSsq<true> E{16, Mb, ssqM, ssqA};
            if (PH & 2) pg8::gemm_phase<EpiRowSsq<true>, pg8::StaticOrder, true, true>(lds, g, S, E, tid);
        }
        GSYNC();
        { PHASE_IDS(); row_phase(l == 0 ? x_in : out, out, Mb, ssqM, post_mix + l * DM, HA, ssq2, gw, ngw, lane); }
        GSYNC();
        {
            PHASE_IDS(); pg8::Gemm g{HA, (const bf16_t*)(wl + WL_GU), T, 2 * DFF, DM}; pg8::StaticOrder S; S.init(T, 2 * DFF, G, bx);
            EpiGU E{0, ssq2, ACT};
            if (PH & 4) pg8::gemm_phase<EpiGU, pg8::StaticOrder, true, true>(lds, g, S, E, tid);
        }
        GSYNC();
        {
            PHASE_IDS(); pg8::Gemm g{ACT, (const bf16_t*)(wl + WL_DOWN), T, DM, DFF}; pg8::StaticOrder S; S.init(T, DM, G, bx);
            EpiRowSsq<false> E{0, Fb, ssqF, nullptr};
            if (PH & 8) pg8::gemm_phase<EpiRowSsq<false>, pg8::StaticOrder, true, true>(lds, g, S, E, tid);
        }
        GSYNC();
        { PHASE_IDS(); row_phase(out, out, Fb, ssqF, post_ffn + l * DM, HA, ssq3, gw, ngw, lane); }
        GSYNC();
        {
            PHASE_IDS(); int kpp = DPLE; asm volatile("" : "+s"(kpp)); pg8::Gemm g{PBF + (size_t)l * T * DPLE, (const bf16_t*)(wl + WL_PP), T, DM, kpp}; pg8::StaticOrder S; S.init(T, DM, G, bx);
            EpiPlain E{0, PP};
            if (PH & 16) pg8::gemm_phase<EpiPlain, pg8::StaticOrder, true, true>(lds, g, S, E, tid);
        }
        {
            PHASE_IDS(); pg8::Gemm g{HA, (const bf16_t*)(wl + WL_PG), T, DM, DM}; pg8::StaticOrder S; S.init(T, DM, G, bx);
            EpiPle E{0, ssq3, PP, out, (bf16_t*)wl, stat + (SQ_X + (l + 1 < DEPTH ? l + 1 : 0)) * T, l + 1 < DEPTH ? 1 : 0};
            if (PH & 32) pg8::gemm_phase<EpiPle, pg8::StaticOrder, true, true>(lds, g, S, E, tid);
        }
        if (l + 1 < DEPTH) GSYNC();
    }
}

extern "C" void kernel_launch(void* const* d_in, const int* in_sizes, int n_in, void* d_out, int out_size, void* d_ws, size_t ws_size, hipStream_t stream) {
    static int grid = 0;
    if (grid == 0) {
        if (n_in != 19 || out_size != T * DM || ws_size < WS_END) { fprintf(stderr, "kernel_launch: unexpected shapes (n_in %d out %d ws %zu need %zu)\n", n_in, out_size, ws_size, (size_t)WS_END); grid = -1; return; }
        int dev = 0, cus = 0, per_cu = 0;
        hipGetDevice(&dev);
        hipDeviceGetAttribute(&cus, hipDeviceAttributeMultiprocessorCount, dev);
        if (hipFuncSetAttribute((const void*)fwd_megakernel, hipFuncAttributeMaxDynamicSharedMemorySize, LDS_BYTES) != hipSuccess) { fprintf(stderr, "kernel_launch: hipFuncSetAttribute failed\n"); grid = -1; return; }
        if (hipOccupancyMaxActiveBlocksPerMultiprocessor(&per_cu, (const void*)fwd_megakernel, NTHR, LDS_BYTES) != hipSuccess || per_cu < 1) { fprintf(stderr, "kernel_launch: occupancy query gave %d\n", per_cu); per_cu = 1; }
        (void)hipGetLastError();
        grid = cus * per_cu;
    }
    if (grid < 0) return;
    Args a{};
    for (int i = 0; i < 19; ++i) a.in[i] = d_in[i];
    a.out = (float*)d_out; a.ws = (unsigned char*)d_ws;
    void* kargs[] = {&a};
    hipError_t e = hipLaunchCooperativeKernel((const void*)fwd_megakernel, dim3(grid), dim3(NTHR), kargs, LDS_BYTES, stream);
    if (e != hipSuccess) fprintf(stderr, "cooperative launch failed: %s (grid %d)\n", hipGetErrorString(e), grid);
}
```

Before: 4.553 ms.

## Keep residual stream in bf16 between phases and use fixed-point atomic row sums

The fp32 residual stream is no longer written to and re-read from the output buffer at every row phase. It is carried as bf16 in the HA/weight-scratch buffers and written to fp32 only in the final PLE epilogue. Row sum-of-squares accumulators switch from float atomics to 64-bit fixed-point integer atomics, which makes the reductions deterministic. This cuts global memory traffic in the row phases and the PLE epilogue, at the cost of bf16 rounding of the residual, which may hurt accuracy, plus 64-bit atomics and a larger stat buffer.

```diff
diff --git a/kernel.hip b/kernel.hip
--- a/kernel.hip
+++ b/kernel.hip
@@ -173,14 +173,14 @@
 
 constexpr size_t MiB = 1u << 20;
 constexpr size_t WS_STAT = 0;
-constexpr size_t WS_LBT = 768 * 1024;
-constexpr size_t WS_BAR = 800 * 1024;
-constexpr size_t WS_CS = 1 * MiB;
-constexpr size_t WS_W = 5 * MiB;
+constexpr size_t WS_LBT = 1536 * 1024;
+constexpr size_t WS_BAR = 1600 * 1024;
+constexpr size_t WS_CS = 2 * MiB;
+constexpr size_t WS_W = 6 * MiB;
 constexpr size_t WL_IN = 0, WL_OUT = 22 * MiB, WL_GU = 30 * MiB, WL_DOWN = 74 * MiB, WL_PG = 96 * MiB, WL_PP = 104 * MiB, WL_SIZE = 105 * MiB;
-constexpr size_t WS_PBF = 215 * MiB;
-constexpr size_t WS_HA = 231 * MiB;
-constexpr size_t WS_R = 295 * MiB;
+constexpr size_t WS_PBF = 216 * MiB;
+constexpr size_t WS_HA = 232 * MiB;
+constexpr size_t WS_R = 296 * MiB;
 constexpr size_t WS_QH = WS_R, WS_K = WS_R + 64 * MiB, WS_V = WS_R + 72 * MiB, WS_G = WS_R + 80 * MiB, WS_KIN = WS_R + 144 * MiB, WS_HI = WS_R + 176 * MiB, WS_HG = WS_R + 208 * MiB;
 constexpr size_t WS_M = WS_G, WS_ACT = WS_R, WS_F = WS_R + 176 * MiB, WS_PP = WS_R;
 constexpr size_t WS_DEC = WS_R + 240 * MiB;
@@ -200,13 +200,17 @@
     for (int o = 1; o < 64; o <<= 1) v += shx(v, lane, o);
     return v;
 }
+typedef unsigned long long u64;
+__device__ __forceinline__ u64 fx_enc(float q) { return (u64)__float2ll_rn(q * 16777216.0f); }
+__device__ __forceinline__ float fx_dec(u64 v) { return __ll2float_rn((long long)v) * (1.0f / 16777216.0f); }
+__device__ __forceinline__ void fx_add(u64* p, float q) { atomicAdd(p, fx_enc(q)); }
 __device__ __forceinline__ float sigmoidf_(float z) { return 1.0f / (1.0f + __expf(-z)); }
 __device__ __forceinline__ float siluf_(float z) { return z / (1.0f + __expf(-z)); }
 
 struct EpiIn {
     static constexpr bool PERM = true, MID = false;
     int kmid;
-    const float* ssqX; const float* cs; const float* lb;
+    const u64* ssqX; const float* cs; const float* lb;
     bf16_t* QH; bf16_t* Kb; bf16_t* Vb; float* G; bf16_t* KIN; bf16_t* HI; bf16_t* HG;
     __device__ __forceinline__ void mid(f32x4 (&acc)[2][2][4][2], const Unit& u, int wr, int wc, int fr, int fq) const {}
     __device__ __forceinline__ void operator()(const f32x4 (&acc)[2][2][4][2], const Unit& u, int wr, int wc, int fr, int fq) const {
@@ -216,7 +220,7 @@
 #pragma unroll
             for (int m = 0; m < 4; ++m) {
                 const int row = u.pm * 256 + ai * 128 + wr * 64 + m * 16 + fr;
-                const float rs = rsqrtf(ssqX[row] * (1.0f / DM) + EPS);
+                const float rs = rsqrtf(fx_dec(ssqX[row]) * (1.0f / DM) + EPS);
                 if (pn <= 4) {
                     const int d0 = 8 * fq;
                     const f32x4 c0 = *(const f32x4*)(cs + (size_t)row * 64 + d0), c1 = *(const f32x4*)(cs + (size_t)row * 64 + d0 + 4);
@@ -276,14 +280,14 @@
 template <bool MIDS> struct EpiRowSsq {
     static constexpr bool PERM = true, MID = MIDS;
     int kmid;
-    bf16_t* O; float* ssq; const float* ssqA;
+    bf16_t* O; u64* ssq; const u64* ssqA;
     __device__ __forceinline__ void mid(f32x4 (&acc)[2][2][4][2], const Unit& u, int wr, int wc, int fr, int fq) const {
 #pragma unroll
         for (int ai = 0; ai < 2; ++ai)
 #pragma unroll
             for (int m = 0; m < 4; ++m) {
                 const int row = u.pm * 256 + ai * 128 + wr * 64 + m * 16 + fr;
-                const float s = rsqrtf(ssqA[row] * (1.0f / 1024.0f) + EPS);
+                const float s = rsqrtf(fx_dec(ssqA[row]) * (1.0f / 1024.0f) + EPS);
 #pragma unroll
                 for (int bj = 0; bj < 2; ++bj)
 #pragma unroll
@@ -305,7 +309,7 @@
                     *(u32x4*)(O + (size_t)row * 2048 + u.pn * 256 + bj * 128 + wc * 32 + 8 * fq) = w;
                 }
                 q += shx(q, fq * 16 + fr, 16); q += shx(q, fq * 16 + fr, 32);
-                if (fq == 0) atomicAdd(ssq + row, q);
+                if (fq == 0) fx_add(ssq + row, q);
                 asm volatile("" ::: "memory");
             }
     }
@@ -314,7 +318,7 @@
 struct EpiGU {
     static constexpr bool PERM = true, MID = false;
     int kmid;
-    const float* ssq2; bf16_t* ACT;
+    const u64* ssq2; bf16_t* ACT;
     __device__ __forceinline__ void mid(f32x4 (&acc)[2][2][4][2], const Unit& u, int wr, int wc, int fr, int fq) const {}
     __device__ __forceinline__ void operator()(const f32x4 (&acc)[2][2][4][2], const Unit& u, int wr, int wc, int fr, int fq) const {
 #pragma unroll
@@ -322,7 +326,7 @@
 #pragma unroll
             for (int m = 0; m < 4; ++m) {
                 const int row = u.pm * 256 + ai * 128 + wr * 64 + m * 16 + fr;
-                const float rs = rsqrtf(ssq2[row] * (1.0f / DM) + EPS);
+                const float rs = rsqrtf(fx_dec(ssq2[row]) * (1.0f / DM) + EPS);
                 f32x4 o0, o1;
 #pragma unroll
                 for (int j = 0; j < 4; ++j) {
@@ -361,7 +365,7 @@
 struct EpiPle {
     static constexpr bool PERM = true, MID = false;
     int kmid;
-    const float* ssq3; const bf16_t* PP; float* X; bf16_t* HA; float* ssqN; int has_next;
+    const u64* ssq3; const bf16_t* PP; const bf16_t* XB; float* OUT; bf16_t* HAn; u64* ssqN; int has_next;
     __device__ __forceinline__ void mid(f32x4 (&acc)[2][2][4][2], const Unit& u, int wr, int wc, int fr, int fq) const {}
     __device__ __forceinline__ void operator()(const f32x4 (&acc)[2][2][4][2], const Unit& u, int wr, int wc, int fr, int fq) const {
 #pragma unroll
@@ -369,24 +373,23 @@
 #pragma unroll
             for (int m = 0; m < 4; ++m) {
                 const int row = u.pm * 256 + ai * 128 + wr * 64 + m * 16 + fr;
-                const float rs = rsqrtf(ssq3[row] * (1.0f / DM) + EPS);
+                const float rs = rsqrtf(fx_dec(ssq3[row]) * (1.0f / DM) + EPS);
                 float q = 0.f;
 #pragma unroll
                 for (int bj = 0; bj < 2; ++bj) {
                     const size_t off = (size_t)row * 2048 + u.pn * 256 + bj * 128 + wc * 32 + 8 * fq;
-                    const u32x4 pw = *(const u32x4*)(PP + off);
-                    f32x4 x0 = *(const f32x4*)(X + off), x1 = *(const f32x4*)(X + off + 4);
+                    const u32x4 pw = *(const u32x4*)(PP + off); const u32x4 xv = *(const u32x4*)(XB + off);
+                    f32x4 x0 = (f32x4){bflo(xv.x), bfhi(xv.x), bflo(xv.y), bfhi(xv.y)}, x1 = (f32x4){bflo(xv.z), bfhi(xv.z), bflo(xv.w), bfhi(xv.w)};
                     const f32x4 v0 = acc[ai][bj][m][0] * rs, v1 = acc[ai][bj][m][1] * rs;
                     x0[0] += bflo(pw.x) * sigmoidf_(v0[0]); x0[1] += bfhi(pw.x) * sigmoidf_(v0[1]); x0[2] += bflo(pw.y) * sigmoidf_(v0[2]); x0[3] += bfhi(pw.y) * sigmoidf_(v0[3]);
                     x1[0] += bflo(pw.z) * sigmoidf_(v1[0]); x1[1] += bfhi(pw.z) * sigmoidf_(v1[1]); x1[2] += bflo(pw.w) * sigmoidf_(v1[2]); x1[3] += bfhi(pw.w) * sigmoidf_(v1[3]);
-                    *(f32x4*)(X + off) = x0; *(f32x4*)(X + off + 4) = x1;
                     if (has_next) {
                         q += (x0[0] * x0[0] + x0[1] * x0[1]) + (x0[2] * x0[2] + x0[3] * x0[3]) + (x1[0] * x1[0] + x1[1] * x1[1]) + (x1[2] * x1[2] + x1[3] * x1[3]);
                         u32x4 w; w.x = cvt_pk_bf16(x0[0], x0[1]); w.y = cvt_pk_bf16(x0[2], x0[3]); w.z = cvt_pk_bf16(x1[0], x1[1]); w.w = cvt_pk_bf16(x1[2], x1[3]);
-                        *(u32x4*)(HA + off) = w;
-                    }
+                        *(u32x4*)(HAn + off) = w;
+                    } else { *(f32x4*)(OUT + off) = x0; *(f32x4*)(OUT + off + 4) = x1; }
                 }
-                if (has_next) { q += shx(q, fq * 16 + fr, 16); q += shx(q, fq * 16 + fr, 32); if (fq == 0) atomicAdd(ssqN + row, q); }
+                if (has_next) { q += shx(q, fq * 16 + fr, 16); q += shx(q, fq * 16 + fr, 32); if (fq == 0) fx_add(ssqN + row, q); }
                 asm volatile("" ::: "memory");
             }
     }
@@ -406,29 +409,31 @@
 
 struct Args { const void* in[19]; float* out; unsigned char* ws; };
 
-__device__ __forceinline__ void row_phase(const float* xsrc, float* xdst, const bf16_t* Mb, const float* ssqIn, const float* gain, bf16_t* HA, float* ssqOut, int gw, int ngw, int lane) {
+template <bool SRC_F32>
+__device__ __forceinline__ void row_phase(const float* xsrc32, const bf16_t* xsrc16, const bf16_t* Mb, const u64* ssqIn, const float* gain, bf16_t* XB, u64* ssqOut, int gw, int ngw, int lane) {
     for (int row = gw; row < T; row += ngw) {
-        const float rm = rsqrtf(ssqIn[row] * (1.0f / DM) + EPS);
+        const float rm = rsqrtf(fx_dec(ssqIn[row]) * (1.0f / DM) + EPS);
         float ss = 0.f;
 #pragma unroll
         for (int j = 0; j < 4; ++j) {
             const int c = j * 512 + lane * 8; const size_t off = (size_t)row * 2048 + c;
             const u32x4 mv = *(const u32x4*)(Mb + off);
-            f32x4 x0 = *(const f32x4*)(xsrc + off), x1 = *(const f32x4*)(xsrc + off + 4);
+            f32x4 x0, x1;
+            if (SRC_F32) { x0 = *(const f32x4*)(xsrc32 + off); x1 = *(const f32x4*)(xsrc32 + off + 4); }
+            else { const u32x4 xv = *(const u32x4*)(xsrc16 + off); x0 = (f32x4){bflo(xv.x), bfhi(xv.x), bflo(xv.y), bfhi(xv.y)}; x1 = (f32x4){bflo(xv.z), bfhi(xv.z), bflo(xv.w), bfhi(xv.w)}; }
             const f32x4 g0 = *(const f32x4*)(gain + c), g1 = *(const f32x4*)(gain + c + 4);
             x0[0] += bflo(mv.x) * rm * g0[0]; x0[1] += bfhi(mv.x) * rm * g0[1]; x0[2] += bflo(mv.y) * rm * g0[2]; x0[3] += bfhi(mv.y) * rm * g0[3];
             x1[0] += bflo(mv.z) * rm * g1[0]; x1[1] += bfhi(mv.z) * rm * g1[1]; x1[2] += bflo(mv.w) * rm * g1[2]; x1[3] += bfhi(mv.w) * rm * g1[3];
-            *(f32x4*)(xdst + off) = x0; *(f32x4*)(xdst + off + 4) = x1;
             u32x4 w; w.x = pk2(x0[0], x0[1]); w.y = pk2(x0[2], x0[3]); w.z = pk2(x1[0], x1[1]); w.w = pk2(x1[2], x1[3]);
-            *(u32x4*)(HA + off) = w;
+            *(u32x4*)(XB + off) = w;
             ss += (x0[0] * x0[0] + x0[1] * x0[1]) + (x0[2] * x0[2] + x0[3] * x0[3]) + (x1[0] * x1[0] + x1[1] * x1[1]) + (x1[2] * x1[2] + x1[3] * x1[3]);
         }
         ss = wave_sum(ss, lane);
-        if (lane == 0) ssqOut[row] = ss;
-    }
-}
-
-__device__ __forceinline__ void attn_naive(bf16_t* QH, const bf16_t* Kb, const bf16_t* Vb, const float* sinks, float* ssqA, int gtid, int nthr) {
+        if (lane == 0) ssqOut[row] = fx_enc(ss);
+    }
+}
+
+__device__ __forceinline__ void attn_naive(bf16_t* QH, const bf16_t* Kb, const bf16_t* Vb, const float* sinks, u64* ssqA, int gtid, int nthr) {
     for (int item = gtid; item < T * 16; item += nthr) {
         const int head = item / T, row = item % T, b = row / SEQ, t = row % SEQ, hk = head >> 2;
         float q[64], acc[64];
@@ -463,7 +468,7 @@
             for (int e = 0; e < 8; ++e) { o[e] = acc[8 * c + e] * il; ss += o[e] * o[e]; }
             u32x4 w; w.x = pk2(o[0], o[1]); w.y = pk2(o[2], o[3]); w.z = pk2(o[4], o[5]); w.w = pk2(o[6], o[7]); op[c] = w;
         }
-        atomicAdd(ssqA + row, ss);
+        fx_add(ssqA + row, ss);
     }
 }
 
@@ -521,7 +526,7 @@
 }
 constexpr int AT_KSTR = 144, AT_VSTR = 528, AT_VOFF = 256 * AT_KSTR;
 
-__device__ __forceinline__ void attn_unit(LAS unsigned char* lds, bf16_t* QH, const bf16_t* Kb, const bf16_t* Vb, const float* sinks, float* ssqA, int unit, int tid, int lane, int wave) {
+__device__ __forceinline__ void attn_unit(LAS unsigned char* lds, bf16_t* QH, const bf16_t* Kb, const bf16_t* Vb, const float* sinks, u64* ssqA, int unit, int tid, int lane, int wave) {
     const int hk = unit & 3, n = (unit >> 2) & 31, b = unit >> 7;
     const long rowbase = (long)b * SEQ + n * 128 - 128;
     LAS unsigned char* Ks = lds; LAS unsigned char* Vt = lds + AT_VOFF;
@@ -601,7 +606,7 @@
                 *(u32x2*)(qp + 32 * dt + 8 * gp + 4 * h) = w;
             }
         ss += shx(ss, lane, 32);
-        if (h == 0) atomicAdd(ssqA + qrow, ss);
+        if (h == 0) fx_add(ssqA + qrow, ss);
     }
     __syncthreads();
 }
@@ -878,7 +883,7 @@
     const float* w_gate = (const float*)args.in[13]; const float* w_up = (const float*)args.in[14]; const float* w_down = (const float*)args.in[15];
     const float* ple_gain = (const float*)args.in[16]; const float* w_pg = (const float*)args.in[17]; const float* w_pp = (const float*)args.in[18];
     float* out = args.out;
-    float* stat = (float*)(ws + WS_STAT); float* lbt = (float*)(ws + WS_LBT); float* cs = (float*)(ws + WS_CS);
+    u64* stat = (u64*)(ws + WS_STAT); float* lbt = (float*)(ws + WS_LBT); float* cs = (float*)(ws + WS_CS);
     bf16_t* PBF = (bf16_t*)(ws + WS_PBF); bf16_t* HA = (bf16_t*)(ws + WS_HA); float* tmpO = (float*)(ws + WS_HA);
     bf16_t* QH = (bf16_t*)(ws + WS_QH); bf16_t* Kb = (bf16_t*)(ws + WS_K); bf16_t* Vb = (bf16_t*)(ws + WS_V); float* Gb = (float*)(ws + WS_G);
     bf16_t* KIN = (bf16_t*)(ws + WS_KIN); bf16_t* HI = (bf16_t*)(ws + WS_HI); bf16_t* HG = (bf16_t*)(ws + WS_HG);
@@ -922,7 +927,7 @@
             { const int kb = r / 64, nb = r % 64;
                 tr_item(w_pp + (size_t)l * DPLE * DM, DM, DPLE, kb * 64, nb * 32, (bf16_t*)(wl + WL_PP), nb * 32, nullptr, scr, lane); }
         }
-        for (int i = gtid; i < 11 * T; i += nthr) stat[T + i] = 0.f;
+        for (int i = gtid; i < 11 * T; i += nthr) stat[T + i] = 0ull;
         for (int i = gtid; i < 1024; i += nthr) {
             const float l0 = lb_logits[i], l1 = lb_logits[1024 + i];
             lbt[i] = 0.f; lbt[1024 + i] = 1.0f / (1.0f + expf(l0 - l1));
@@ -951,7 +956,7 @@
             ss += (x0[0] * x0[0] + x0[1] * x0[1]) + (x0[2] * x0[2] + x0[3] * x0[3]) + (x1[0] * x1[0] + x1[1] * x1[1]) + (x1[2] * x1[2] + x1[3] * x1[3]);
         }
         ss = wave_sum(ss, lane);
-        if (lane == 0) stat[(SQ_X + 0) * T + row] = ss;
+        if (lane == 0) stat[(SQ_X + 0) * T + row] = fx_enc(ss);
     } }
     grid.sync();
     const XcdBarrier xbar = xcd_barrier_post(barw, xst);
@@ -959,8 +964,8 @@
 
     for (int l = 0; l < DEPTH; ++l) {
         unsigned char* wl = ws + WS_W + (size_t)l * WL_SIZE;
-        float* ssqX = stat + (SQ_X + l) * T; float* ssqA = stat + (SQ_A + l) * T; float* ssqM = stat + (SQ_M + l) * T;
-        float* ssq2 = stat + (SQ_2 + l) * T; float* ssqF = stat + (SQ_F + l) * T; float* ssq3 = stat + (SQ_3 + l) * T;
+        u64* ssqX = stat + (SQ_X + l) * T; u64* ssqA = stat + (SQ_A + l) * T; u64* ssqM = stat + (SQ_M + l) * T;
+        u64* ssq2 = stat + (SQ_2 + l) * T; u64* ssqF = stat + (SQ_F + l) * T; u64* ssq3 = stat + (SQ_3 + l) * T;
         {
             PHASE_IDS(); pg8::Gemm g{l == 0 ? HA : (const bf16_t*)(ws + WS_W + (size_t)(l - 1) * WL_SIZE), (const bf16_t*)(wl + WL_IN), T, DIN, DM}; pg8::StaticOrder S; S.init(T, DIN, G, bx);
             EpiIn E{0, ssqX, cs, lbt + l * 1024, QH, Kb, Vb, Gb, KIN, HI, HG};
@@ -991,7 +996,9 @@
             if (PH & 2) pg8::gemm_phase<EpiRowSsq<true>, pg8::StaticOrder, true, true>(lds, g, S, E, tid);
         }
         GSYNC();
-        { PHASE_IDS(); row_phase(l == 0 ? x_in : out, out, Mb, ssqM, post_mix + l * DM, HA, ssq2, gw, ngw, lane); }
+        { PHASE_IDS();
+          if (l == 0) row_phase<true>(x_in, nullptr, Mb, ssqM, post_mix + l * DM, HA, ssq2, gw, ngw, lane);
+          else row_phase<false>(nullptr, (const bf16_t*)(ws + WS_W + (size_t)(l - 1) * WL_SIZE), Mb, ssqM, post_mix + l * DM, HA, ssq2, gw, ngw, lane); }
         GSYNC();
         {
             PHASE_IDS(); pg8::Gemm g{HA, (const bf16_t*)(wl + WL_GU), T, 2 * DFF, DM}; pg8::StaticOrder S; S.init(T, 2 * DFF, G, bx);
@@ -1005,7 +1012,7 @@
             if (PH & 8) pg8::gemm_phase<EpiRowSsq<false>, pg8::StaticOrder, true, true>(lds, g, S, E, tid);
         }
         GSYNC();
-        { PHASE_IDS(); row_phase(out, out, Fb, ssqF, post_ffn + l * DM, HA, ssq3, gw, ngw, lane); }
+        { PHASE_IDS(); row_phase<false>(nullptr, HA, Fb, ssqF, post_ffn + l * DM, HA, ssq3, gw, ngw, lane); }
         GSYNC();
         {
             PHASE_IDS(); int kpp = DPLE; asm volatile("" : "+s"(kpp)); pg8::Gemm g{PBF + (size_t)l * T * DPLE, (const bf16_t*)(wl + WL_PP), T, DM, kpp}; pg8::StaticOrder S; S.init(T, DM, G, bx);
@@ -1014,7 +1021,7 @@
         }
         {
             PHASE_IDS(); pg8::Gemm g{HA, (const bf16_t*)(wl + WL_PG), T, DM, DM}; pg8::StaticOrder S; S.init(T, DM, G, bx);
-            EpiPle E{0, ssq3, PP, out, (bf16_t*)wl, stat + (SQ_X + (l + 1 < DEPTH ? l + 1 : 0)) * T, l + 1 < DEPTH ? 1 : 0};
+            EpiPle E{0, ssq3, PP, HA, out, (bf16_t*)wl, stat + (SQ_X + (l + 1 < DEPTH ? l + 1 : 0)) * T, l + 1 < DEPTH ? 1 : 0};
             if (PH & 32) pg8::gemm_phase<EpiPle, pg8::StaticOrder, true, true>(lds, g, S, E, tid);
         }
         if (l + 1 < DEPTH) GSYNC();
```

New measurement: 4.364 ms. 4.2% less time.
